# Kernel tuning notes

Hardware: AMD Instinct MI355X
Metric: run time of the kernel (lower is better)

## Reference

```python
"""One inference step (DEPTH layers) of a hybrid causal decoder trunk, run for a prompt group and a sample group that share all weights.

Per layer (pre-RMSNorm, plain residual adds):
  1. parallel head groups on one normalised input h = rmsnorm(x):
     a single combined projection h @ w_in is split column-wise into
       q (8 heads x 64), k, v (2 kv heads x 64)  -> sliding-window GQA (window 128) with per-head sinks and ALiBi
       u (4 channel groups x 128)                -> multi-scale causal pooling mixer (windows 2,4,8,16)
     outputs concatenated -> one output projection w_out
  2. cross-attention (4 heads x 256) into 256 memory tokens
  3. squared-ReLU MLP (hidden 4*D_MODEL)
then one final RMSNorm.

Inputs:
  x_prompt    (BATCH, SEQ, D_MODEL)            positions 0..SEQ-1
  x_sample    (DEC_BATCH, DEC_SEQ, D_MODEL)    positions PAST_LEN..PAST_LEN+DEC_SEQ-1
  cache_win_k (DEPTH, DEC_BATCH, WINDOW, N_KV_HEADS, HEAD_DIM)  k rows of positions PAST_LEN-WINDOW..PAST_LEN-1
  cache_win_v (DEPTH, DEC_BATCH, WINDOW, N_KV_HEADS, HEAD_DIM)
  state_pool  (DEPTH, DEC_BATCH, POOL_HIST, POOL_WIDTH)          pooling-mixer inputs u of positions PAST_LEN-15..PAST_LEN-1
  cache_mem_k (DEPTH, DEC_BATCH, N_MEM, N_CROSS_HEADS, CROSS_HEAD_DIM)
  cache_mem_v (DEPTH, DEC_BATCH, N_MEM, N_CROSS_HEADS, CROSS_HEAD_DIM)
  mem_prompt  (BATCH, N_MEM, D_MODEL)
  weights (leading DEPTH axis except g_final).

Returns the tuple
  (y_prompt      (BATCH, SEQ, D_MODEL),
   y_sample      (DEC_BATCH, DEC_SEQ, D_MODEL),
   win_k_prompt  (DEPTH, BATCH, WINDOW, N_KV_HEADS, HEAD_DIM),
   win_v_prompt  (DEPTH, BATCH, WINDOW, N_KV_HEADS, HEAD_DIM),
   pool_prompt   (DEPTH, BATCH, POOL_HIST, POOL_WIDTH),
   mem_k_prompt  (DEPTH, BATCH, N_MEM, N_CROSS_HEADS, CROSS_HEAD_DIM),
   mem_v_prompt  (DEPTH, BATCH, N_MEM, N_CROSS_HEADS, CROSS_HEAD_DIM),
   win_k_sample  (DEPTH, DEC_BATCH, WINDOW, N_KV_HEADS, HEAD_DIM),
   win_v_sample  (DEPTH, DEC_BATCH, WINDOW, N_KV_HEADS, HEAD_DIM),
   pool_sample   (DEPTH, DEC_BATCH, POOL_HIST, POOL_WIDTH))
"""
import jax, jax.numpy as jnp
from jax import lax

D_MODEL = 1024
BATCH = 4
SEQ = 4096
DEPTH = 1
DEC_BATCH = 128
DEC_SEQ = 8
PAST_LEN = 16384

HEAD_DIM = 64
ATTN_WIDTH = D_MODEL // 2
N_HEADS = ATTN_WIDTH // HEAD_DIM
N_KV_HEADS = N_HEADS // 4
GROUP = N_HEADS // N_KV_HEADS
KV_WIDTH = N_KV_HEADS * HEAD_DIM
WINDOW = 128
BLOCK = WINDOW
POOL_WIDTH = D_MODEL - ATTN_WIDTH
POOL_WINDOWS = (2, 4, 8, 16)
N_POOL_GROUPS = len(POOL_WINDOWS)
POOL_GROUP_WIDTH = POOL_WIDTH // N_POOL_GROUPS
POOL_HIST = max(POOL_WINDOWS) - 1
IN_WIDTH = ATTN_WIDTH + 2 * KV_WIDTH + POOL_WIDTH
N_MEM = 256
N_CROSS_HEADS = 4
CROSS_HEAD_DIM = D_MODEL // N_CROSS_HEADS
D_FF = 4 * D_MODEL
RMS_EPS = 1e-5
NEG_INF = -1e30


def _rmsnorm(x, g):
    xf = x.astype(jnp.float32)
    xf = xf * lax.rsqrt(jnp.mean(xf * xf, axis=-1, keepdims=True) + RMS_EPS)
    return (xf * g.astype(jnp.float32)).astype(x.dtype)


def _alibi_slopes():
    return 2.0 ** (-8.0 * jnp.arange(1, N_HEADS + 1, dtype=jnp.float32) / N_HEADS)


def _mixer_in(x, g_mix, w_in):
    B, L, _ = x.shape
    h = _rmsnorm(x, g_mix)
    proj = h @ w_in
    q = proj[..., :ATTN_WIDTH].reshape(B, L, N_KV_HEADS, GROUP, HEAD_DIM)
    k = proj[..., ATTN_WIDTH:ATTN_WIDTH + KV_WIDTH].reshape(B, L, N_KV_HEADS, HEAD_DIM)
    v = proj[..., ATTN_WIDTH + KV_WIDTH:ATTN_WIDTH + 2 * KV_WIDTH].reshape(B, L, N_KV_HEADS, HEAD_DIM)
    u = proj[..., ATTN_WIDTH + 2 * KV_WIDTH:]
    return q, k, v, u


def _window_probs(scores, qpos, kpos, sinks):
    dist = qpos[..., :, None] - kpos[..., None, :]
    valid = (dist >= 0) & (dist <= WINDOW) & (kpos[..., None, :] >= 0)
    dist = dist[..., None, None, :, :].astype(jnp.float32)
    valid = valid[..., None, None, :, :]
    slopes = _alibi_slopes().reshape(N_KV_HEADS, GROUP, 1, 1)
    logits = jnp.where(valid, scores - slopes * dist, NEG_INF)
    sink = jnp.broadcast_to(sinks.astype(jnp.float32).reshape(N_KV_HEADS, GROUP, 1, 1),
                            logits.shape[:-1] + (1,))
    p = jax.nn.softmax(jnp.concatenate([logits, sink], axis=-1), axis=-1)
    return p[..., :-1]


def _window_attn_prompt(q, k, v, sinks):
    B, S = q.shape[:2]
    nb = S // BLOCK
    qb = q.reshape(B, nb, BLOCK, N_KV_HEADS, GROUP, HEAD_DIM)
    kb = k.reshape(B, nb, BLOCK, N_KV_HEADS, HEAD_DIM)
    vb = v.reshape(B, nb, BLOCK, N_KV_HEADS, HEAD_DIM)
    pad = jnp.zeros_like(kb[:, :1])
    k2 = jnp.concatenate([jnp.concatenate([pad, kb[:, :-1]], axis=1), kb], axis=2)
    v2 = jnp.concatenate([jnp.concatenate([pad, vb[:, :-1]], axis=1), vb], axis=2)
    scores = jnp.einsum('bnqkgd,bnskd->bnkgqs', qb, k2).astype(jnp.float32) * (HEAD_DIM ** -0.5)
    blk = jnp.arange(nb, dtype=jnp.int32)[:, None] * BLOCK
    qpos = blk + jnp.arange(BLOCK, dtype=jnp.int32)[None, :]
    kpos = blk - BLOCK + jnp.arange(2 * BLOCK, dtype=jnp.int32)[None, :]
    p = _window_probs(scores, qpos, kpos, sinks)
    o = jnp.einsum('bnkgqs,bnskd->bnqkgd', p.astype(v.dtype), v2)
    return o.reshape(B, S, ATTN_WIDTH)


def _window_attn_sample(q, k, v, cache_k, cache_v, sinks):
    B, T = q.shape[:2]
    kc = jnp.concatenate([cache_k, k], axis=1)
    vc = jnp.concatenate([cache_v, v], axis=1)
    n_keys = kc.shape[1]
    scores = jnp.einsum('btkgd,bskd->bkgts', q, kc).astype(jnp.float32) * (HEAD_DIM ** -0.5)
    qpos = PAST_LEN + jnp.arange(T, dtype=jnp.int32)
    kpos = PAST_LEN - cache_k.shape[1] + jnp.arange(n_keys, dtype=jnp.int32)
    p = _window_probs(scores, qpos, kpos, sinks)
    o = jnp.einsum('bkgts,bskd->btkgd', p.astype(v.dtype), vc)
    return o.reshape(B, T, ATTN_WIDTH), kc[:, -WINDOW:], vc[:, -WINDOW:]


def _pool_mix(u, u_prev, start_pos, w_pool, pool_scale):
    B, L, _ = u.shape
    full = jnp.concatenate([u_prev, u], axis=1)
    cs = jnp.cumsum(full.astype(jnp.float32), axis=1)
    cs = jnp.pad(cs, ((0, 0), (1, 0), (0, 0)))
    hi = cs[:, POOL_HIST + 1:]
    pos = start_pos + jnp.arange(L, dtype=jnp.int32)
    means = []
    for g, w in enumerate(POOL_WINDOWS):
        ch = slice(g * POOL_GROUP_WIDTH, (g + 1) * POOL_GROUP_WIDTH)
        lo = cs[:, POOL_HIST + 1 - w:POOL_HIST + 1 - w + L, ch]
        cnt = jnp.minimum(pos + 1, w).astype(jnp.float32)[None, :, None]
        means.append((hi[..., ch] - lo) / cnt)
    d = (jnp.concatenate(means, axis=-1) - u.astype(jnp.float32)).astype(u.dtype)
    d = d.reshape(B, L, N_POOL_GROUPS, POOL_GROUP_WIDTH)
    y = jnp.einsum('blgc,gce->blge', d, w_pool).reshape(B, L, POOL_WIDTH)
    return y * pool_scale, full[:, -POOL_HIST:]


def _mem_kv(mem, g_mem, w_ck, w_cv):
    B = mem.shape[0]
    hm = _rmsnorm(mem, g_mem)
    k = (hm @ w_ck).reshape(B, N_MEM, N_CROSS_HEADS, CROSS_HEAD_DIM)
    v = (hm @ w_cv).reshape(B, N_MEM, N_CROSS_HEADS, CROSS_HEAD_DIM)
    return k, v


def _layer_tail(x, attn_o, pool_o, mem_k, mem_v, w_out, g_cross, w_cq, w_co, g_ffn, w_up, w_down):
    B, L, _ = x.shape
    x = x + jnp.concatenate([attn_o, pool_o], axis=-1) @ w_out
    h = _rmsnorm(x, g_cross)
    q = (h @ w_cq).reshape(B, L, N_CROSS_HEADS, CROSS_HEAD_DIM)
    s = jnp.einsum('blhd,bmhd->bhlm', q, mem_k).astype(jnp.float32) * (CROSS_HEAD_DIM ** -0.5)
    p = jax.nn.softmax(s, axis=-1)
    o = jnp.einsum('bhlm,bmhd->blhd', p.astype(mem_v.dtype), mem_v).reshape(B, L, D_MODEL)
    x = x + o @ w_co
    h = _rmsnorm(x, g_ffn)
    x = x + jnp.square(jax.nn.relu(h @ w_up)) @ w_down
    return x


def setup_inputs(seed: int = 0) -> dict:
    key = jax.random.key(seed)
    ks = jax.random.split(key, 26)
    f32 = jnp.float32

    def nrm(k, shape, scale=1.0):
        return jax.random.normal(k, shape, f32) * scale

    def gain(k, shape):
        return 1.0 + 0.05 * jax.random.normal(k, shape, f32)

    return {
        'x_prompt': nrm(ks[0], (BATCH, SEQ, D_MODEL)),
        'x_sample': nrm(ks[1], (DEC_BATCH, DEC_SEQ, D_MODEL)),
        'cache_win_k': nrm(ks[2], (DEPTH, DEC_BATCH, WINDOW, N_KV_HEADS, HEAD_DIM)),
        'cache_win_v': nrm(ks[3], (DEPTH, DEC_BATCH, WINDOW, N_KV_HEADS, HEAD_DIM)),
        'state_pool': nrm(ks[4], (DEPTH, DEC_BATCH, POOL_HIST, POOL_WIDTH)),
        'cache_mem_k': nrm(ks[5], (DEPTH, DEC_BATCH, N_MEM, N_CROSS_HEADS, CROSS_HEAD_DIM)),
        'cache_mem_v': nrm(ks[6], (DEPTH, DEC_BATCH, N_MEM, N_CROSS_HEADS, CROSS_HEAD_DIM)),
        'mem_prompt': nrm(ks[7], (BATCH, N_MEM, D_MODEL)),
        'g_mix': gain(ks[8], (DEPTH, D_MODEL)),
        'w_in': nrm(ks[9], (DEPTH, D_MODEL, IN_WIDTH), D_MODEL ** -0.5),
        'attn_sinks': nrm(ks[10], (DEPTH, N_HEADS)),
        'w_pool': nrm(ks[11], (DEPTH, N_POOL_GROUPS, POOL_GROUP_WIDTH, POOL_GROUP_WIDTH), POOL_GROUP_WIDTH ** -0.5),
        'pool_scale': gain(ks[12], (DEPTH, POOL_WIDTH)),
        'w_out': nrm(ks[13], (DEPTH, D_MODEL, D_MODEL), D_MODEL ** -0.5),
        'g_cross': gain(ks[14], (DEPTH, D_MODEL)),
        'g_mem': gain(ks[15], (DEPTH, D_MODEL)),
        'w_cq': nrm(ks[16], (DEPTH, D_MODEL, D_MODEL), D_MODEL ** -0.5),
        'w_ck': nrm(ks[17], (DEPTH, D_MODEL, D_MODEL), D_MODEL ** -0.5),
        'w_cv': nrm(ks[18], (DEPTH, D_MODEL, D_MODEL), D_MODEL ** -0.5),
        'w_co': nrm(ks[19], (DEPTH, D_MODEL, D_MODEL), D_MODEL ** -0.5),
        'g_ffn': gain(ks[20], (DEPTH, D_MODEL)),
        'w_up': nrm(ks[21], (DEPTH, D_MODEL, D_FF), D_MODEL ** -0.5),
        'w_down': nrm(ks[22], (DEPTH, D_FF, D_MODEL), D_FF ** -0.5),
        'g_final': gain(ks[23], (D_MODEL,)),
    }


def reference(x_prompt, x_sample, cache_win_k, cache_win_v, state_pool, cache_mem_k, cache_mem_v,
              mem_prompt, g_mix, w_in, attn_sinks, w_pool, pool_scale, w_out, g_cross, g_mem,
              w_cq, w_ck, w_cv, w_co, g_ffn, w_up, w_down, g_final):
    xp, xs = x_prompt, x_sample
    wk_p, wv_p, pool_p, mk_p, mv_p = [], [], [], [], []
    wk_s, wv_s, pool_s = [], [], []
    for l in range(DEPTH):
        q, k, v, u = _mixer_in(xp, g_mix[l], w_in[l])
        attn_o = _window_attn_prompt(q, k, v, attn_sinks[l])
        u_prev = jnp.zeros((u.shape[0], POOL_HIST, POOL_WIDTH), u.dtype)
        pool_o, pool_new = _pool_mix(u, u_prev, 0, w_pool[l], pool_scale[l])
        mem_k, mem_v = _mem_kv(mem_prompt, g_mem[l], w_ck[l], w_cv[l])
        xp = _layer_tail(xp, attn_o, pool_o, mem_k, mem_v, w_out[l], g_cross[l], w_cq[l], w_co[l],
                         g_ffn[l], w_up[l], w_down[l])
        wk_p.append(k[:, -WINDOW:])
        wv_p.append(v[:, -WINDOW:])
        pool_p.append(pool_new)
        mk_p.append(mem_k)
        mv_p.append(mem_v)
        q, k, v, u = _mixer_in(xs, g_mix[l], w_in[l])
        attn_o, k_buf, v_buf = _window_attn_sample(q, k, v, cache_win_k[l], cache_win_v[l], attn_sinks[l])
        pool_o, pool_new = _pool_mix(u, state_pool[l], PAST_LEN, w_pool[l], pool_scale[l])
        xs = _layer_tail(xs, attn_o, pool_o, cache_mem_k[l], cache_mem_v[l], w_out[l], g_cross[l],
                         w_cq[l], w_co[l], g_ffn[l], w_up[l], w_down[l])
        wk_s.append(k_buf)
        wv_s.append(v_buf)
        pool_s.append(pool_new)
    y_prompt = _rmsnorm(xp, g_final)
    y_sample = _rmsnorm(xs, g_final)
    return (y_prompt, y_sample,
            jnp.stack(wk_p), jnp.stack(wv_p), jnp.stack(pool_p), jnp.stack(mk_p), jnp.stack(mv_p),
            jnp.stack(wk_s), jnp.stack(wv_s), jnp.stack(pool_s))
```

## Files before the change

kernel.hip:

```cpp
#include <hip/hip_runtime.h>
#include <cstdio>
#include <cstdint>

#ifndef MK_N_LAUNCHES
#define MK_N_LAUNCHES 1
#endif

constexpr int D = 1024, BATCH = 4, SEQ = 4096, DEC_B = 128, DEC_T = 8, PAST = 16384;
constexpr int HD = 64, AW = 512, NH = 8, NKV = 2, KVW = 128, WIN = 128, PW = 512, PHIST = 15, INW = 1280;
constexpr int NMEM = 256, NCH = 4, CHD = 256, DFF = 4096;
constexpr int MP = BATCH * SEQ, MS = DEC_B * DEC_T, M = MP + MS;
constexpr float EPS = 1e-5f;
constexpr float LOG2E = 1.4426950408889634f;

constexpr size_t O_YP = 0, O_YS = O_YP + (size_t)MP * D, O_WKP = O_YS + (size_t)MS * D, O_WVP = O_WKP + (size_t)BATCH * WIN * KVW,
                 O_PP = O_WVP + (size_t)BATCH * WIN * KVW, O_MKP = O_PP + (size_t)BATCH * PHIST * PW, O_MVP = O_MKP + (size_t)BATCH * NMEM * D,
                 O_WKS = O_MVP + (size_t)BATCH * NMEM * D, O_WVS = O_WKS + (size_t)DEC_B * WIN * KVW, O_PS = O_WVS + (size_t)DEC_B * WIN * KVW,
                 O_END = O_PS + (size_t)DEC_B * PHIST * PW;
static_assert(O_END == 25262080, "output size");

constexpr size_t MiB = 1u << 20;
constexpr size_t WS_CTL = 0, CTL_ZERO_BYTES = 1 * MiB;
constexpr size_t WS_WIN = 5 * MiB;
constexpr size_t WS_WCKV = 8 * MiB;
constexpr size_t WS_WO2 = 12 * MiB;
constexpr size_t WS_WCQ = 14 * MiB, WS_WCO = 16 * MiB;
constexpr size_t WS_WUP = 18 * MiB;
constexpr size_t WS_WDN = 26 * MiB;
constexpr size_t WS_HM = 34 * MiB;
constexpr size_t WS_MK = 36 * MiB, WS_MV = 38 * MiB;
constexpr size_t WS_MVT = 40 * MiB;
constexpr size_t WS_XN0 = 42 * MiB;
constexpr size_t WS_Q = 76 * MiB;
constexpr size_t WS_K = 93 * MiB, WS_V = 98 * MiB;
constexpr size_t WS_U = 103 * MiB;
constexpr size_t WS_A2 = 120 * MiB;
constexpr size_t WS_XB = 154 * MiB;
constexpr size_t WS_CQ = 188 * MiB;
constexpr size_t WS_OC = 222 * MiB;
constexpr size_t WS_P = 256 * MiB;
constexpr size_t WS_H = 288 * MiB;
constexpr size_t WS_END = 424 * MiB;
constexpr int CW_BAR = 4096;
constexpr size_t WS_RSS = 1 * MiB;
constexpr size_t RSS_BYTES = (size_t)M * 16 * 4;

constexpr int LDS_BYTES = 147456;
constexpr int NTHREADS = 512, NWAVES = 8;

typedef unsigned short bf16_t;
typedef short bf16x8 __attribute__((ext_vector_type(8)));
typedef float f32x4 __attribute__((ext_vector_type(4)));
typedef unsigned u32x2 __attribute__((ext_vector_type(2)));
typedef unsigned u32x4 __attribute__((ext_vector_type(4)));
#define LAS __attribute__((address_space(3)))

__device__ __forceinline__ unsigned f2bf(float f) { unsigned u = __builtin_bit_cast(unsigned, f); return (u + 0x7fffu + ((u >> 16) & 1u)) >> 16; }
__device__ __forceinline__ unsigned pk2(float lo, float hi) { return f2bf(lo) | (f2bf(hi) << 16); }
__device__ __forceinline__ float bf2f(bf16_t h) { return __builtin_bit_cast(float, (unsigned)h << 16); }
__device__ __forceinline__ float wave_sum(float v) {
#pragma unroll
    for (int o = 1; o < 64; o <<= 1) v += __shfl_xor(v, o);
    return v;
}
__device__ __forceinline__ float wave_max(float v) {
#pragma unroll
    for (int o = 1; o < 64; o <<= 1) v = fmaxf(v, __shfl_xor(v, o));
    return v;
}

__device__ __forceinline__ float rstd_from_slots(const float* rss, int row) {
    const f32x4* p = (const f32x4*)(rss + (size_t)row * 16); const f32x4 a = p[0], b = p[1], c = p[2], d = p[3];
    const float s = ((a[0] + a[1]) + (a[2] + a[3])) + ((b[0] + b[1]) + (b[2] + b[3])) + ((c[0] + c[1]) + (c[2] + c[3])) + ((d[0] + d[1]) + (d[2] + d[3]));
    return rsqrtf(s * (1.0f / D) + EPS);
}
#define XB_TMO      128
#define XB_XCNT(j)  (256  + 64 * (j))
#define XB_XSUB(j)  (1280 + 64 * (j))
#define XB_XGEN(j)  (2304 + 64 * (j))
#define XB_TOP      3328
#define XB_TOPGEN   3392
#define XCD_BAR_WORDS 3456
#define XB_SPIN_CAP (1u << 18)
__device__ __forceinline__ unsigned xb_ld(unsigned* p)              { return __hip_atomic_load(p, __ATOMIC_RELAXED, __HIP_MEMORY_SCOPE_AGENT); }
__device__ __forceinline__ unsigned xb_add(unsigned* p, unsigned v) { return __hip_atomic_fetch_add(p, v, __ATOMIC_RELAXED, __HIP_MEMORY_SCOPE_AGENT); }
__device__ __forceinline__ unsigned xb_xcc_id() { return (unsigned)__builtin_amdgcn_s_getreg((3 << 11) | 20) & 0xFu; }
#define XB_SPIN(cond, bar) do { unsigned _sp = 0; while (cond) { __builtin_amdgcn_s_sleep(1); \
    if ((++_sp & 255u) == 0u) { if (xb_ld(&(bar)[XB_TMO])) break; if (_sp > XB_SPIN_CAP) { atomicAdd(&(bar)[XB_TMO], 1u); break; } } } } while (0)
struct XcdBarrier { unsigned* bar; unsigned x; volatile LAS unsigned* st; };
__device__ __forceinline__ XcdBarrier xcd_barrier_post(unsigned* bar, volatile LAS unsigned* st) {
    XcdBarrier b; b.bar = bar; b.x = xb_xcc_id(); b.st = st;
    if (threadIdx.x == 0) (void)xb_add(&bar[XB_XCNT(b.x)], 1u);
    return b;
}
__device__ __forceinline__ void xcd_barrier_complete(unsigned* bar, unsigned x, unsigned& nloc, unsigned& nx) {
    const unsigned G = gridDim.x * gridDim.y * gridDim.z;
    unsigned sum, cnt, mine, sp = 0u;
    for (;;) {
        sum = 0u; cnt = 0u; mine = 0u;
#pragma unroll
        for (unsigned j = 0; j < 16; ++j) { const unsigned c = xb_ld(&bar[XB_XCNT(j)]); sum += c; cnt += (c > 0u) ? 1u : 0u; mine = (j == x) ? c : mine; }
        if (sum == G) break;
        __builtin_amdgcn_s_sleep(1);
        if ((++sp & 255u) == 0u) { if (xb_ld(&bar[XB_TMO])) break; if (sp > XB_SPIN_CAP) { atomicAdd(&bar[XB_TMO], 1u); break; } }
    }
    nloc = mine > 0u ? mine : 1u; nx = cnt > 0u ? cnt : 1u;
}
__device__ __forceinline__ void xcd_barrier(const XcdBarrier& b) {
    asm volatile("s_waitcnt vmcnt(0)" ::: "memory");
    __syncthreads();
    if (threadIdx.x == 0) {
        unsigned* bar = b.bar;
        __builtin_amdgcn_s_waitcnt(0);
        unsigned nloc = b.st[0], nx = b.st[1];
        if (nloc == 0u) { xcd_barrier_complete(bar, b.x, nloc, nx); b.st[0] = nloc; b.st[1] = nx; }
        const unsigned old = xb_add(&bar[XB_XSUB(b.x)], 1u);
        const unsigned gen = old / nloc;
        if (old + 1u == (gen + 1u) * nloc) {
            __builtin_amdgcn_fence(__ATOMIC_RELEASE, "agent");
            asm volatile("s_waitcnt vmcnt(0)" ::: "memory");
            const unsigned og = xb_add(&bar[XB_TOP], 1u);
            const unsigned tg = og / nx;
            if (og + 1u == (tg + 1u) * nx) xb_add(&bar[XB_TOPGEN], 1u);
            else XB_SPIN(xb_ld(&bar[XB_TOPGEN]) == tg, bar);
            __builtin_amdgcn_fence(__ATOMIC_ACQUIRE, "agent");
            xb_add(&bar[XB_XGEN(b.x)], 1u);
            asm volatile("s_waitcnt vmcnt(0)" ::: "memory");
        } else {
            XB_SPIN(xb_ld(&bar[XB_XGEN(b.x)]) == gen, bar);
            __builtin_amdgcn_fence(__ATOMIC_ACQUIRE, "agent");
            asm volatile("s_waitcnt vmcnt(0)" ::: "memory");
        }
    }
    __syncthreads();
}

struct Args {
    const float *x_prompt, *x_sample, *cache_win_k, *cache_win_v, *state_pool, *cache_mem_k, *cache_mem_v, *mem_prompt;
    const float *g_mix, *w_in, *attn_sinks, *w_pool, *pool_scale, *w_out, *g_cross, *g_mem, *w_cq, *w_ck, *w_cv, *w_co, *g_ffn, *w_up, *w_down, *g_final;
    float* out; unsigned char* ws; int ph_lo, ph_hi;
};

template <class Epi>
__device__ __forceinline__ void gemm_naive(const bf16_t* A, int lda, const bf16_t* Bt, int ldb, int Mr, int N, int K, const Epi& epi) {
    const int wid = threadIdx.x >> 6, lane = threadIdx.x & 63, wr = wid >> 2, wc = wid & 3, fr = lane & 15, fq = lane >> 4;
    const int tn_n = N / 256, ntiles = (Mr / 128) * tn_n;
    for (int t = blockIdx.x; t < ntiles; t += gridDim.x) {
        const int tm = t / tn_n, tn = t % tn_n;
        const int r0 = tm * 128 + wr * 64, c0 = tn * 256 + wc * 64;
        f32x4 acc[4][4];
#pragma unroll
        for (int i = 0; i < 4; ++i)
#pragma unroll
            for (int j = 0; j < 4; ++j) acc[i][j] = (f32x4){0.f, 0.f, 0.f, 0.f};
        const bf16_t* ap = A + (size_t)(r0 + fr) * lda + fq * 8;
        const bf16_t* bp = Bt + (size_t)(c0 + fr) * ldb + fq * 8;
        for (int k0 = 0; k0 < K; k0 += 32) {
            bf16x8 a[4], b[4];
#pragma unroll
            for (int i = 0; i < 4; ++i) a[i] = *(const bf16x8*)(ap + (size_t)(i * 16) * lda + k0);
#pragma unroll
            for (int j = 0; j < 4; ++j) b[j] = *(const bf16x8*)(bp + (size_t)(j * 16) * ldb + k0);
#pragma unroll
            for (int i = 0; i < 4; ++i)
#pragma unroll
                for (int j = 0; j < 4; ++j) acc[i][j] = __builtin_amdgcn_mfma_f32_16x16x32_bf16(b[j], a[i], acc[i][j], 0, 0, 0);
        }
        epi(acc, r0 + fr, c0 + 4 * fq, fq);
    }
}

struct EpiProj {
    bf16_t *Q, *Kb, *Vb, *U; float* out;
    __device__ __forceinline__ void operator()(const f32x4 (&acc)[4][4], int row0, int col0, int) const {
#pragma unroll
        for (int i = 0; i < 4; ++i) {
            const int row = row0 + 16 * i;
            const bool samp = row >= MP;
            int b, t; if (!samp) { b = row / SEQ; t = row % SEQ; } else { b = (row - MP) / DEC_T; t = (row - MP) % DEC_T; }
#pragma unroll
            for (int j = 0; j < 4; ++j) {
                const int col = col0 + 16 * j; const f32x4 v = acc[i][j];
                if (col < AW) {
                    const float s = 0.125f * LOG2E;
                    *(u32x2*)(Q + (size_t)row * AW + col) = (u32x2){pk2(v[0] * s, v[1] * s), pk2(v[2] * s, v[3] * s)};
                } else if (col < AW + 2 * KVW) {
                    const bool isv = col >= AW + KVW; const int c = col - AW - (isv ? KVW : 0);
                    *(u32x2*)((isv ? Vb : Kb) + (size_t)row * KVW + c) = (u32x2){pk2(v[0], v[1]), pk2(v[2], v[3])};
                    if (!samp) { if (t >= SEQ - WIN) *(f32x4*)(out + (isv ? O_WVP : O_WKP) + ((size_t)b * WIN + (t - (SEQ - WIN))) * KVW + c) = v; }
                    else *(f32x4*)(out + (isv ? O_WVS : O_WKS) + ((size_t)b * WIN + (WIN - DEC_T + t)) * KVW + c) = v;
                } else {
                    const int c = col - AW - 2 * KVW;
                    *(u32x2*)(U + (size_t)row * PW + c) = (u32x2){pk2(v[0], v[1]), pk2(v[2], v[3])};
                    if (!samp) { if (t >= SEQ - PHIST) *(f32x4*)(out + O_PP + ((size_t)b * PHIST + (t - (SEQ - PHIST))) * PW + c) = v; }
                    else *(f32x4*)(out + O_PS + ((size_t)b * PHIST + (PHIST - DEC_T + t)) * PW + c) = v;
                }
            }
        }
    }
};
struct EpiMemKV {
    bf16_t *MK, *MV; float* out;
    __device__ __forceinline__ void operator()(const f32x4 (&acc)[4][4], int row0, int col0, int) const {
#pragma unroll
        for (int i = 0; i < 4; ++i)
#pragma unroll
            for (int j = 0; j < 4; ++j) {
                const int row = row0 + 16 * i, col = col0 + 16 * j; const f32x4 v = acc[i][j];
                const bool isv = col >= D; const int c = col - (isv ? D : 0);
                *(f32x4*)(out + (isv ? O_MVP : O_MKP) + (size_t)row * D + c) = v;
                *(u32x2*)((isv ? MV : MK) + (size_t)row * D + c) = (u32x2){pk2(v[0], v[1]), pk2(v[2], v[3])};
            }
    }
};
struct EpiResid {
    const float* base; float* X; bf16_t* XB; float* rss;
    __device__ __forceinline__ void operator()(const f32x4 (&acc)[4][4], int row0, int col0, int fq) const {
#pragma unroll
        for (int i = 0; i < 4; ++i) {
            const int row = row0 + 16 * i; float s = 0.f;
#pragma unroll
            for (int j = 0; j < 4; ++j) {
                const int col = col0 + 16 * j;
                const f32x4 v = *(const f32x4*)(base + (size_t)row * D + col) + acc[i][j];
                *(f32x4*)(X + (size_t)row * D + col) = v;
                if (XB) *(u32x2*)(XB + (size_t)row * D + col) = (u32x2){pk2(v[0], v[1]), pk2(v[2], v[3])};
                s += (v[0] * v[0] + v[1] * v[1]) + (v[2] * v[2] + v[3] * v[3]);
            }
            s += __shfl_xor(s, 16); s += __shfl_xor(s, 32);
            if (fq == 0) atomicAdd(rss + row, s);
        }
    }
};
template <int ACT>
struct EpiRowScale {
    bf16_t* O; int ldo; const float* rss; float scale;
    __device__ __forceinline__ void operator()(const f32x4 (&acc)[4][4], int row0, int col0, int) const {
#pragma unroll
        for (int i = 0; i < 4; ++i) {
            const int row = row0 + 16 * i; const float rs = rsqrtf(rss[row] * (1.0f / D) + EPS);
#pragma unroll
            for (int j = 0; j < 4; ++j) {
                const int col = col0 + 16 * j; f32x4 v = acc[i][j] * rs;
                if (ACT == 1) {
#pragma unroll
                    for (int e = 0; e < 4; ++e) { const float r = fmaxf(v[e], 0.f); v[e] = r * r; }
                }
                v = v * scale;
                *(u32x2*)(O + (size_t)row * ldo + col) = (u32x2){pk2(v[0], v[1]), pk2(v[2], v[3])};
            }
        }
    }
};


namespace pg8 {
constexpr int BM = 256, BK = 64, HALF = 128, HTB = HALF * BK * 2, STAGE_BYTES = 8 * HTB, NXCD = 8, WGM = 8;
__host__ __device__ __forceinline__ int lds_byte(int r, int c) { const int st = (r >> 4) * 2 + (c >> 5), rr = r & 15, cc = c & 31, ob = rr * 64 + cc * 2; return st * 1024 + (ob ^ (((ob >> 9) & 1) << 5)); }
__host__ __device__ __forceinline__ void stage_rc(int b, int& R, int& C) { const int st = b / 1024, sb = b % 1024, swz = sb ^ (((sb >> 9) & 1) << 5); R = (st >> 1) * 16 + swz / 64; C = (st & 1) * 32 + (swz % 64) / 2; }
__host__ __device__ __forceinline__ int perm32(int rho) { const int n = rho >> 4, i = rho & 15; return 8 * (i >> 2) + 4 * n + (i & 3); }

struct Unit { const char* a; const char* b; int pm, pn, kind; };
struct Seg { const bf16_t* A; const bf16_t* B; int nM, nN, kind; };
template <int NSEG> struct SegOrder {
    Seg s[NSEG]; int G, c; size_t pa, pb;
    __device__ __forceinline__ bool next(int i, Unit& u) const {
        long L = (long)i * G + c;
#pragma unroll
        for (int k = 0; k < NSEG; ++k) {
            const int nM = s[k].nM, nN = s[k].nN, nwg = nM * nN;
            if (L < nwg) {
                int wgid = (int)L; { const int q = nwg / NXCD, r = nwg % NXCD, xcd = wgid % NXCD, off = wgid / NXCD; wgid = (xcd < r ? xcd * (q + 1) : r * (q + 1) + (xcd - r) * q) + off; }
                const int nig = WGM * nN, gid = wgid / nig, fm = gid * WGM, gsz = (nM - fm) < WGM ? (nM - fm) : WGM;
                u.pm = fm + ((wgid % nig) % gsz); u.pn = (wgid % nig) / gsz; u.kind = s[k].kind;
                u.a = (const char*)s[k].A + (size_t)u.pm * pa; u.b = (const char*)s[k].B + (size_t)u.pn * pb; return true;
            }
            L -= nwg;
        }
        return false;
    }
};
__device__ __forceinline__ unsigned cvt_pk_bf16(float lo, float hi) { unsigned r; asm volatile("v_cvt_pk_bf16_f32 %0, %1, %2" : "=v"(r) : "v"(lo), "v"(hi)); return r; }
__device__ __forceinline__ u32x4 pack8(const f32x4 v0, const f32x4 v1) { u32x4 w; w.x = cvt_pk_bf16(v0[0], v0[1]); w.y = cvt_pk_bf16(v0[2], v0[3]); w.z = cvt_pk_bf16(v1[0], v1[1]); w.w = cvt_pk_bf16(v1[2], v1[3]); return w; }

template <class Epi, class Sched, bool ALIGN_EPI, bool SP2>
__device__ __forceinline__ void gemm_phase(LAS unsigned char* lds, const int lda, const int ldb, const int K, const Sched& S, const Epi& E) {
    int tid_ = threadIdx.x; asm volatile("" : "+v"(tid_));
    const int tid = tid_, wid = __builtin_amdgcn_readfirstlane(tid >> 6), lane = tid & 63, wr = wid >> 2, wc = wid & 3, fr = lane & 15, fq = lane >> 4;
    const int nt = K / BK;
    unsigned voffA[2], voffB[2];
#pragma unroll
    for (int i = 0; i < 2; ++i) { int R, C; stage_rc(tid * 16 + i * 8192, R, C); const int Rb = Epi::PERM ? ((R & ~31) + perm32(R & 31)) : R;
        voffA[i] = (unsigned)(R * lda + C) * 2u; voffB[i] = (unsigned)(Rb * ldb + C) * 2u; }
    const size_t kstep = (size_t)(BK * 2);
    const size_t hstepA = (size_t)HALF * lda * 2, hstepB = (size_t)HALF * ldb * 2;
    const unsigned ldsw = (unsigned)wid * 1024u;
    const int aoff = lds_byte(wr * 64 + fr, fq * 8), boff = lds_byte(wc * 32 + fr, fq * 8);
#define PG8_SA(b, h) (((b) * 2 + (h)) * HTB)
#define PG8_SB(b, h) ((4 + (b) * 2 + (h)) * HTB)
#define PG8_STAGE(bufoff, gbase, voff) do { _Pragma("unroll") for (int _i = 0; _i < 2; ++_i) \
        __builtin_amdgcn_global_load_lds((const unsigned*)((const char*)(gbase) + (voff)[_i]), (LAS unsigned*)(lds + (bufoff) + ldsw + _i * 8192), 16, 0, 0); } while (0)
#define PG8_LDA(dst, b, h) do { _Pragma("unroll") for (int m = 0; m < 4; ++m) _Pragma("unroll") for (int k = 0; k < 2; ++k) dst[m][k] = *(const LAS bf16x8*)(lds + PG8_SA(b, h) + aoff + m * 2048 + k * 1024); } while (0)
#define PG8_LDB(dst, b, h) do { _Pragma("unroll") for (int n = 0; n < 2; ++n) _Pragma("unroll") for (int k = 0; k < 2; ++k) dst[n][k] = *(const LAS bf16x8*)(lds + PG8_SB(b, h) + boff + n * 2048 + k * 1024); } while (0)
#define PG8_MMA(ai, bj, At, Bt) do { __builtin_amdgcn_s_setprio(1); _Pragma("unroll") for (int m = 0; m < 4; ++m) _Pragma("unroll") for (int n = 0; n < 2; ++n) _Pragma("unroll") for (int k = 0; k < 2; ++k) \
        acc[ai][bj][m][n] = __builtin_amdgcn_mfma_f32_16x16x32_bf16(Bt[n][k], At[m][k], acc[ai][bj][m][n], 0, 0, 0); __builtin_amdgcn_s_setprio(0); } while (0)
#define PG8_WAIT_V(n) asm volatile("s_waitcnt vmcnt(" #n ")" ::: "memory")
#define PG8_WAIT_L(n) asm volatile("s_waitcnt lgkmcnt(" #n ")" ::: "memory")
#define PG8_BAR __builtin_amdgcn_s_barrier()
#define PG8_SCHED __builtin_amdgcn_sched_barrier(0)
    Unit cur, nxt; int ui = 0;
    if (!S.next(0, cur)) return;
    f32x4 acc[2][2][4][2];
#pragma unroll
    for (int a = 0; a < 2; ++a)
#pragma unroll
        for (int b = 0; b < 2; ++b)
#pragma unroll
            for (int m = 0; m < 4; ++m)
#pragma unroll
                for (int n = 0; n < 2; ++n) acc[a][b][m][n] = (f32x4){0.f, 0.f, 0.f, 0.f};
    bf16x8 At[4][2], B0[2][2], B1[2][2];
    const char* cA = cur.a; const char* cB = cur.b;
    if constexpr (SP2) {
        PG8_STAGE(PG8_SB(0, 0), cB, voffB); PG8_STAGE(PG8_SB(0, 1), cB + hstepB, voffB); PG8_STAGE(PG8_SA(0, 0), cA, voffA); PG8_STAGE(PG8_SA(0, 1), cA + hstepA, voffA);
        if (wr == 1) PG8_BAR;
        PG8_WAIT_V(2); PG8_BAR;
        PG8_STAGE(PG8_SB(1, 0), cB + kstep, voffB); PG8_STAGE(PG8_SA(1, 0), cA + kstep, voffA); PG8_STAGE(PG8_SB(1, 1), cB + hstepB + kstep, voffB);
        PG8_WAIT_V(6); PG8_BAR;
    } else {
        PG8_STAGE(PG8_SB(0, 0), cB, voffB); PG8_STAGE(PG8_SA(0, 0), cA, voffA); PG8_STAGE(PG8_SB(0, 1), cB + hstepB, voffB); PG8_STAGE(PG8_SA(0, 1), cA + hstepA, voffA);
        if (wr == 1) PG8_BAR;
        PG8_WAIT_V(4); PG8_BAR;
        PG8_STAGE(PG8_SB(1, 0), cB + kstep, voffB); PG8_STAGE(PG8_SA(1, 0), cA + kstep, voffA); PG8_STAGE(PG8_SB(1, 1), cB + hstepB + kstep, voffB);
        PG8_WAIT_V(6); PG8_BAR;
    }
    for (;;) {
        const bool has_next = S.next(ui + 1, nxt);
        const char* nA = has_next ? nxt.a : cA; const char* nB = has_next ? nxt.b : cB;
        for (int t = 0; t < nt; t += 2) {
            const bool last = (t == nt - 2);
            const char* a1 = cA + (size_t)(t + 1) * kstep;
            const char* a2 = last ? nA : cA + (size_t)(t + 2) * kstep; const char* b2 = last ? nB : cB + (size_t)(t + 2) * kstep;
            const char* a3 = a2 + kstep; const char* b3 = b2 + kstep;
            if constexpr (SP2) {
            PG8_LDB(B0, 0, 0); PG8_LDB(B1, 0, 1); PG8_SCHED; PG8_LDA(At, 0, 0); PG8_STAGE(PG8_SA(1, 1), a1 + hstepA, voffA);
            PG8_WAIT_V(8); PG8_WAIT_L(0); PG8_BAR; PG8_MMA(0, 0, At, B0); PG8_MMA(0, 1, At, B1); PG8_BAR; PG8_SCHED;
            PG8_LDA(At, 0, 1); PG8_STAGE(PG8_SB(0, 0), b2, voffB); PG8_STAGE(PG8_SB(0, 1), b2 + hstepB, voffB); PG8_STAGE(PG8_SA(0, 0), a2, voffA);
            PG8_WAIT_V(8); PG8_WAIT_L(0); PG8_BAR; PG8_MMA(1, 0, At, B0); PG8_MMA(1, 1, At, B1); PG8_BAR; PG8_SCHED;
            PG8_LDB(B0, 1, 0); PG8_LDB(B1, 1, 1); PG8_SCHED; PG8_LDA(At, 1, 0); PG8_STAGE(PG8_SA(0, 1), a2 + hstepA, voffA);
            PG8_WAIT_V(8); PG8_WAIT_L(0); PG8_BAR; PG8_MMA(0, 0, At, B0); PG8_MMA(0, 1, At, B1); PG8_BAR; PG8_SCHED;
            PG8_LDA(At, 1, 1); PG8_STAGE(PG8_SB(1, 0), b3, voffB); PG8_STAGE(PG8_SB(1, 1), b3 + hstepB, voffB); PG8_STAGE(PG8_SA(1, 0), a3, voffA);
            PG8_WAIT_V(8); PG8_WAIT_L(0); PG8_BAR; PG8_MMA(1, 0, At, B0); PG8_MMA(1, 1, At, B1); PG8_BAR; PG8_SCHED;
            } else {
            PG8_LDB(B0, 0, 0); PG8_SCHED; PG8_LDA(At, 0, 0); PG8_STAGE(PG8_SA(1, 1), a1 + hstepA, voffA);
            PG8_WAIT_L(8); PG8_BAR; PG8_WAIT_L(0); PG8_MMA(0, 0, At, B0); PG8_BAR; PG8_SCHED;
            PG8_LDB(B1, 0, 1); PG8_STAGE(PG8_SB(0, 0), b2, voffB);
            PG8_BAR; PG8_WAIT_L(0); PG8_MMA(0, 1, At, B1); PG8_BAR;
            PG8_LDA(At, 0, 1); PG8_STAGE(PG8_SA(0, 0), a2, voffA);
            PG8_BAR; PG8_WAIT_L(0); PG8_MMA(1, 0, At, B0); PG8_BAR; PG8_SCHED;
            PG8_STAGE(PG8_SB(0, 1), b2 + hstepB, voffB);
            PG8_WAIT_V(6); PG8_BAR; PG8_MMA(1, 1, At, B1); PG8_BAR;
            PG8_LDB(B0, 1, 0); PG8_SCHED; PG8_LDA(At, 1, 0); PG8_STAGE(PG8_SA(0, 1), a2 + hstepA, voffA);
            PG8_WAIT_L(8); PG8_BAR; PG8_WAIT_L(0); PG8_MMA(0, 0, At, B0); PG8_BAR; PG8_SCHED;
            PG8_LDB(B1, 1, 1); PG8_STAGE(PG8_SB(1, 0), b3, voffB);
            PG8_BAR; PG8_WAIT_L(0); PG8_MMA(0, 1, At, B1); PG8_BAR;
            PG8_LDA(At, 1, 1); PG8_STAGE(PG8_SA(1, 0), a3, voffA);
            PG8_BAR; PG8_WAIT_L(0); PG8_MMA(1, 0, At, B0); PG8_BAR; PG8_SCHED;
            PG8_STAGE(PG8_SB(1, 1), b3 + hstepB, voffB);
            PG8_WAIT_V(6); PG8_BAR; PG8_MMA(1, 1, At, B1); PG8_BAR;
            }
        }
        if constexpr (ALIGN_EPI) { if (wr == 0) PG8_BAR; }
        if constexpr (!Epi::AFTER_DRAIN) { E(acc, cur, wr, wc, fr, fq); }
        if (!has_next) break;
#pragma unroll
        for (int a = 0; a < 2; ++a)
#pragma unroll
            for (int b = 0; b < 2; ++b)
#pragma unroll
                for (int m = 0; m < 4; ++m)
#pragma unroll
                    for (int n = 0; n < 2; ++n) acc[a][b][m][n] = (f32x4){0.f, 0.f, 0.f, 0.f};
        cur = nxt; cA = nA; cB = nB; ++ui;
        if constexpr (ALIGN_EPI) { if (wr == 1) PG8_BAR; }
    }
    PG8_WAIT_V(0);
    if constexpr (!ALIGN_EPI) { if (wr == 0) PG8_BAR; }
    PG8_BAR;
    if constexpr (Epi::AFTER_DRAIN) { E.fused(acc, cur, wr, wc, fr, fq, lds, wid, lane); }
#undef PG8_SA
#undef PG8_SB
#undef PG8_STAGE
#undef PG8_LDA
#undef PG8_LDB
#undef PG8_MMA
#undef PG8_WAIT_V
#undef PG8_WAIT_L
#undef PG8_BAR
#undef PG8_SCHED
}

struct EpiP1 {
    static constexpr bool PERM = true, AFTER_DRAIN = false;
    bf16_t *Q, *Kb, *Vb, *U, *MK, *MV, *MVt; float* out;
    __device__ __forceinline__ void operator()(const f32x4 (&acc)[2][2][4][2], const Unit& u, int wr, int wc, int fr, int fq) const {
        const int cl = wc * 32 + 8 * fq;
        if (u.kind == 0) {
            const bool samp = u.pm >= MP / 256;
#pragma unroll
            for (int ai = 0; ai < 2; ++ai)
#pragma unroll
                for (int m = 0; m < 4; ++m) {
                    const int row = u.pm * 256 + ai * 128 + wr * 64 + m * 16 + fr;
                    int b, t; if (!samp) { b = row / SEQ; t = row % SEQ; } else { b = (row - MP) / DEC_T; t = (row - MP) % DEC_T; }
#pragma unroll
                    for (int bj = 0; bj < 2; ++bj) {
                        const f32x4 v0 = acc[ai][bj][m][0], v1 = acc[ai][bj][m][1];
                        if (u.pn < 2) { const float s = 0.125f * LOG2E; *(u32x4*)(Q + (size_t)row * AW + u.pn * 256 + bj * 128 + cl) = pack8(v0 * s, v1 * s); }
                        else if (u.pn == 2) {
                            *(u32x4*)((bj ? Vb : Kb) + (size_t)row * KVW + cl) = pack8(v0, v1);
                            float* o = nullptr;
                            if (!samp) { if (t >= SEQ - WIN) o = out + (bj ? O_WVP : O_WKP) + ((size_t)b * WIN + (t - (SEQ - WIN))) * KVW + cl; }
                            else o = out + (bj ? O_WVS : O_WKS) + ((size_t)b * WIN + (WIN - DEC_T + t)) * KVW + cl;
                            if (o) { *(f32x4*)o = v0; *(f32x4*)(o + 4) = v1; }
                        } else {
                            const int c = (u.pn - 3) * 256 + bj * 128 + cl;
                            *(u32x4*)(U + (size_t)row * PW + c) = pack8(v0, v1);
                            float* o = nullptr;
                            if (!samp) { if (t >= SEQ - PHIST) o = out + O_PP + ((size_t)b * PHIST + (t - (SEQ - PHIST))) * PW + c; }
                            else o = out + O_PS + ((size_t)b * PHIST + (PHIST - DEC_T + t)) * PW + c;
                            if (o) { *(f32x4*)o = v0; *(f32x4*)(o + 4) = v1; }
                        }
                    }
                }
        } else if (u.kind == 1) {
            const bool isv = u.pn >= 4;
#pragma unroll
            for (int ai = 0; ai < 2; ++ai)
#pragma unroll
                for (int m = 0; m < 4; ++m) {
                    const int row = u.pm * 256 + ai * 128 + wr * 64 + m * 16 + fr;
#pragma unroll
                    for (int bj = 0; bj < 2; ++bj) {
                        const f32x4 v0 = acc[ai][bj][m][0], v1 = acc[ai][bj][m][1];
                        const int c = (u.pn & 3) * 256 + bj * 128 + cl;
                        float* o = out + (isv ? O_MVP : O_MKP) + (size_t)row * D + c; *(f32x4*)o = v0; *(f32x4*)(o + 4) = v1;
                        *(u32x4*)((isv ? MV : MK) + (size_t)row * D + c) = pack8(v0, v1);
                    }
                }
        } else {
#pragma unroll
            for (int ai = 0; ai < 2; ++ai)
#pragma unroll
                for (int m = 0; m < 4; ++m) {
                    const int dd = u.pm * 256 + ai * 128 + wr * 64 + m * 16 + fr;
#pragma unroll
                    for (int bj = 0; bj < 2; ++bj) *(u32x4*)(MVt + ((size_t)u.pn * D + dd) * NMEM + bj * 128 + cl) = pack8(acc[ai][bj][m][0], acc[ai][bj][m][1]);
                }
        }
    }
};
struct EpiResidG {
    static constexpr bool PERM = true, AFTER_DRAIN = false;
    const float* baseP; const float* baseS; float* X; bf16_t* XB; float* rss;
    __device__ __forceinline__ void operator()(const f32x4 (&acc)[2][2][4][2], const Unit& u, int wr, int wc, int fr, int fq) const {
        const float* base = u.pm >= MP / 256 ? baseS : baseP;
        const int col0 = u.pn * 256 + wc * 32 + 8 * fq;
#pragma unroll
        for (int ai = 0; ai < 2; ++ai)
#pragma unroll
            for (int m = 0; m < 4; ++m) {
                const int row = u.pm * 256 + ai * 128 + wr * 64 + m * 16 + fr; float s = 0.f;
#pragma unroll
                for (int bj = 0; bj < 2; ++bj) {
                    const size_t off = (size_t)row * D + col0 + bj * 128;
                    const f32x4 v0 = *(const f32x4*)(base + off) + acc[ai][bj][m][0], v1 = *(const f32x4*)(base + off + 4) + acc[ai][bj][m][1];
                    *(f32x4*)(X + off) = v0; *(f32x4*)(X + off + 4) = v1;
                    if (XB) *(u32x4*)(XB + off) = pack8(v0, v1);
                    s += ((v0[0] * v0[0] + v0[1] * v0[1]) + (v0[2] * v0[2] + v0[3] * v0[3])) + ((v1[0] * v1[0] + v1[1] * v1[1]) + (v1[2] * v1[2] + v1[3] * v1[3]));
                }
                s += __shfl_xor(s, 16); s += __shfl_xor(s, 32);
                if (fq == 0) rss[(size_t)row * 16 + u.pn * 4 + wc] = s;
            }
    }
};
template <int ACT>
struct EpiRowScaleG {
    static constexpr bool PERM = true, AFTER_DRAIN = false;
    bf16_t* O; int ldo; const float* rss; float scale;
    __device__ __forceinline__ void operator()(const f32x4 (&acc)[2][2][4][2], const Unit& u, int wr, int wc, int fr, int fq) const {
        const int col0 = u.pn * 256 + wc * 32 + 8 * fq;
#pragma unroll
        for (int ai = 0; ai < 2; ++ai)
#pragma unroll
            for (int m = 0; m < 4; ++m) {
                const int row = u.pm * 256 + ai * 128 + wr * 64 + m * 16 + fr;
                const float rs = rstd_from_slots(rss, row);
#pragma unroll
                for (int bj = 0; bj < 2; ++bj) {
                    f32x4 v0 = acc[ai][bj][m][0] * rs, v1 = acc[ai][bj][m][1] * rs;
                    if (ACT == 1) {
#pragma unroll
                        for (int e = 0; e < 4; ++e) { const float r0 = fmaxf(v0[e], 0.f), r1 = fmaxf(v1[e], 0.f); v0[e] = r0 * r0; v1[e] = r1 * r1; }
                    }
                    *(u32x4*)(O + (size_t)row * ldo + col0 + bj * 128) = pack8(v0 * scale, v1 * scale);
                }
            }
    }
};

struct OneUnit { Unit u; __device__ __forceinline__ bool next(int i, Unit& o) const { if (i != 0) return false; o = u; return true; } };
struct EpiSoftmaxP {
    static constexpr bool PERM = true, AFTER_DRAIN = true;
    bf16_t* P;
    __device__ __forceinline__ void fused(f32x4 (&acc)[2][2][4][2], const Unit& u, int wr, int wc, int fr, int fq, LAS unsigned char* lds, int wid, int lane) const {
        LAS float* Pm = (LAS float*)lds; LAS float* Ps = Pm + 1024;
#pragma unroll
        for (int ai = 0; ai < 2; ++ai)
#pragma unroll
            for (int m = 0; m < 4; ++m) {
                float mx = -3.0e38f;
#pragma unroll
                for (int bj = 0; bj < 2; ++bj)
#pragma unroll
                    for (int n = 0; n < 2; ++n) { const f32x4 x = acc[ai][bj][m][n]; mx = fmaxf(mx, fmaxf(fmaxf(x[0], x[1]), fmaxf(x[2], x[3]))); }
                mx = fmaxf(mx, __shfl_xor(mx, 16)); mx = fmaxf(mx, __shfl_xor(mx, 32));
                if (fq == 0) Pm[(ai * 128 + wr * 64 + m * 16 + fr) * 4 + wc] = mx;
            }
        asm volatile("s_waitcnt lgkmcnt(0)" ::: "memory"); __builtin_amdgcn_s_barrier(); asm volatile("" ::: "memory");
#pragma unroll
        for (int ai = 0; ai < 2; ++ai)
#pragma unroll
            for (int m = 0; m < 4; ++m) {
                const int rl = ai * 128 + wr * 64 + m * 16 + fr;
                const f32x4 pm4 = *(const LAS f32x4*)(Pm + rl * 4); const float mr = fmaxf(fmaxf(pm4[0], pm4[1]), fmaxf(pm4[2], pm4[3]));
                float s = 0.f;
#pragma unroll
                for (int bj = 0; bj < 2; ++bj)
#pragma unroll
                    for (int n = 0; n < 2; ++n) { f32x4 x = acc[ai][bj][m][n];
#pragma unroll
                        for (int e = 0; e < 4; ++e) { x[e] = __builtin_amdgcn_exp2f(x[e] - mr); s += x[e]; }
                        acc[ai][bj][m][n] = x; }
                s += __shfl_xor(s, 16); s += __shfl_xor(s, 32);
                if (fq == 0) Ps[rl * 4 + wc] = s;
            }
        asm volatile("s_waitcnt lgkmcnt(0)" ::: "memory"); __builtin_amdgcn_s_barrier(); asm volatile("" ::: "memory");
#pragma unroll
        for (int ai = 0; ai < 2; ++ai)
#pragma unroll
            for (int m = 0; m < 4; ++m) {
                const int rl = ai * 128 + wr * 64 + m * 16 + fr;
                const f32x4 ps4 = *(const LAS f32x4*)(Ps + rl * 4); const float inv = 1.0f / ((ps4[0] + ps4[1]) + (ps4[2] + ps4[3]));
#pragma unroll
                for (int bj = 0; bj < 2; ++bj)
                    *(u32x4*)(P + (size_t)(u.pm * 256 + rl) * D + u.pn * 256 + bj * 128 + wc * 32 + 8 * fq) = pack8(acc[ai][bj][m][0] * inv, acc[ai][bj][m][1] * inv);
            }
    }
};
struct EpiStoreBf16 {
    static constexpr bool PERM = true, AFTER_DRAIN = false;
    bf16_t* O;
    __device__ __forceinline__ void operator()(const f32x4 (&acc)[2][2][4][2], const Unit& u, int wr, int wc, int fr, int fq) const {
#pragma unroll
        for (int ai = 0; ai < 2; ++ai)
#pragma unroll
            for (int m = 0; m < 4; ++m) {
                const int row = u.pm * 256 + ai * 128 + wr * 64 + m * 16 + fr;
#pragma unroll
                for (int bj = 0; bj < 2; ++bj) *(u32x4*)(O + (size_t)row * D + u.pn * 256 + bj * 128 + wc * 32 + 8 * fq) = pack8(acc[ai][bj][m][0], acc[ai][bj][m][1]);
            }
    }
};
}


template <class Epi>
__device__ __forceinline__ void gemm_mini(const bf16_t* __restrict__ A, int lda, const bf16_t* __restrict__ Bt, int ldb, int Mr, int N, int K, LAS unsigned char* lds, const Epi& epi) {
    int tid_ = threadIdx.x; asm volatile("" : "+v"(tid_));
    const int tid = tid_, lane = tid & 63, wid = __builtin_amdgcn_readfirstlane(tid >> 6), fr = lane & 15, fq = lane >> 4;
    const int tn_n = N / 64, ntiles = (Mr / 64) * tn_n, ks = K / 8;
    LAS float* red = (LAS float*)lds;
    for (int t = blockIdx.x; t < ntiles; t += gridDim.x) {
        const int tm = t / tn_n, tn = t % tn_n, r0 = tm * 64, c0 = tn * 64;
        f32x4 acc[4][4];
#pragma unroll
        for (int i = 0; i < 4; ++i)
#pragma unroll
            for (int j = 0; j < 4; ++j) acc[i][j] = (f32x4){0.f, 0.f, 0.f, 0.f};
        const bf16_t* ap = A + (size_t)(r0 + fr) * lda + wid * ks + fq * 8;
        const bf16_t* bp = Bt + (size_t)(c0 + fr) * ldb + wid * ks + fq * 8;
#pragma unroll 4
        for (int k0 = 0; k0 < ks; k0 += 32) {
            bf16x8 a[4], b[4];
#pragma unroll
            for (int i = 0; i < 4; ++i) a[i] = *(const bf16x8*)(ap + (size_t)(i * 16) * lda + k0);
#pragma unroll
            for (int j = 0; j < 4; ++j) b[j] = *(const bf16x8*)(bp + (size_t)(j * 16) * ldb + k0);
#pragma unroll
            for (int i = 0; i < 4; ++i)
#pragma unroll
                for (int j = 0; j < 4; ++j) acc[i][j] = __builtin_amdgcn_mfma_f32_16x16x32_bf16(b[j], a[i], acc[i][j], 0, 0, 0);
        }
#pragma unroll
        for (int i = 0; i < 4; ++i)
#pragma unroll
            for (int j = 0; j < 4; ++j) *(LAS f32x4*)(red + (wid * 64 + 16 * i + fr) * 68 + 16 * j + 4 * fq) = acc[i][j];
        __syncthreads();
        const int row = tid >> 3, c8 = (tid & 7) * 8;
        f32x4 v0 = (f32x4){0.f, 0.f, 0.f, 0.f}, v1 = v0;
#pragma unroll
        for (int w = 0; w < 8; ++w) { v0 += *(const LAS f32x4*)(red + (w * 64 + row) * 68 + c8); v1 += *(const LAS f32x4*)(red + (w * 64 + row) * 68 + c8 + 4); }
        epi(r0 + row, c0 + c8, v0, v1, tn);
        __syncthreads();
    }
}
struct MiniResid {
    const float* base; float* X; bf16_t* XB; float* rss;
    __device__ __forceinline__ void operator()(int row, int col, f32x4 v0, f32x4 v1, int tn) const {
        const size_t off = (size_t)row * D + col;
        v0 += *(const f32x4*)(base + off); v1 += *(const f32x4*)(base + off + 4);
        *(f32x4*)(X + off) = v0; *(f32x4*)(X + off + 4) = v1;
        if (XB) *(u32x4*)(XB + off) = pg8::pack8(v0, v1);
        float s = ((v0[0] * v0[0] + v0[1] * v0[1]) + (v0[2] * v0[2] + v0[3] * v0[3])) + ((v1[0] * v1[0] + v1[1] * v1[1]) + (v1[2] * v1[2] + v1[3] * v1[3]));
        s += __shfl_xor(s, 1); s += __shfl_xor(s, 2); s += __shfl_xor(s, 4);
        if ((threadIdx.x & 7) == 0) rss[(size_t)row * 16 + tn] = s;
    }
};
template <int ACT> struct MiniRowScale {
    bf16_t* O; int ldo; const float* rss; float scale;
    __device__ __forceinline__ void operator()(int row, int col, f32x4 v0, f32x4 v1, int) const {
        const float rs = rstd_from_slots(rss, row); v0 = v0 * rs; v1 = v1 * rs;
        if (ACT == 1) {
#pragma unroll
            for (int e = 0; e < 4; ++e) { const float r0 = fmaxf(v0[e], 0.f), r1 = fmaxf(v1[e], 0.f); v0[e] = r0 * r0; v1[e] = r1 * r1; }
        }
        *(u32x4*)(O + (size_t)row * ldo + col) = pg8::pack8(v0 * scale, v1 * scale);
    }
};

__device__ __forceinline__ void conv_weight(const float* W, const float* g, int K, int N, bf16_t* Wt, size_t gt, size_t GT) {
    for (size_t i = gt; i < (size_t)K * N; i += GT) { const int k = (int)(i / N), n = (int)(i % N); Wt[(size_t)n * K + k] = (bf16_t)f2bf(W[i] * (g ? g[k] : 1.f)); }
}
__device__ __forceinline__ void p0_transpose_item(const float* __restrict__ W, const float* __restrict__ g, int N, bf16_t* WT, int ldk, LAS float* scr, int item, int lane) {
    const int nblk = N / 32, kb = item / nblk, nb = item % nblk, k0 = 64 * kb, n0 = 32 * nb;
#pragma unroll 8
    for (int i = 0; i < 32; ++i) { const int kk = 2 * i + (lane >> 5); scr[kk * 33 + (lane & 31)] = W[(size_t)(k0 + kk) * N + n0 + (lane & 31)] * (g ? g[k0 + kk] : 1.0f); }
    asm volatile("s_waitcnt lgkmcnt(0)" ::: "memory");
    const int c = lane & 7;
#pragma unroll
    for (int j = 0; j < 4; ++j) { const int n = (lane >> 3) + 8 * j; const LAS float* s = scr + (8 * c) * 33 + n;
        u32x4 o; o.x = pk2(s[0 * 33], s[1 * 33]); o.y = pk2(s[2 * 33], s[3 * 33]); o.z = pk2(s[4 * 33], s[5 * 33]); o.w = pk2(s[6 * 33], s[7 * 33]);
        *(u32x4*)(WT + (size_t)(n0 + n) * ldk + k0 + 8 * c) = o; }
    asm volatile("s_waitcnt lgkmcnt(0)" ::: "memory");
}
__device__ __forceinline__ void norm_rows(const float* X, bf16_t* O, int rows, int gw, int NGW, int lane) {
    for (int r = gw; r < rows; r += NGW) {
        const f32x4* xr = (const f32x4*)(X + (size_t)r * D) + lane; f32x4 v[4]; float s = 0.f;
#pragma unroll
        for (int j = 0; j < 4; ++j) { v[j] = xr[64 * j]; s += (v[j][0] * v[j][0] + v[j][1] * v[j][1]) + (v[j][2] * v[j][2] + v[j][3] * v[j][3]); }
        const float rs = rsqrtf(wave_sum(s) * (1.f / D) + EPS);
        u32x2* o = (u32x2*)(O + (size_t)r * D) + lane;
#pragma unroll
        for (int j = 0; j < 4; ++j) o[64 * j] = (u32x2){pk2(v[j][0] * rs, v[j][1] * rs), pk2(v[j][2] * rs, v[j][3] * rs)};
    }
}


__device__ __forceinline__ void cross_sample_pair(const float* __restrict__ mk, const float* __restrict__ mv, const bf16_t* __restrict__ CQ, bf16_t* OC, int task0, int ntask, LAS unsigned char* lds) {
    int tid_ = threadIdx.x; asm volatile("" : "+v"(tid_));
    const int tid = tid_, lane = tid & 63, wave = __builtin_amdgcn_readfirstlane(tid >> 6), tk = wave >> 2, mq = wave & 3;
    const int task = task0 + tk; const bool live = task < ntask;
    const int b = (live ? task : 0) / NCH, h = (live ? task : 0) % NCH;
    const int t16 = lane & 15, dq = lane >> 4;
    LAS float* pl = (LAS float*)(lds + wave * 2048);
    LAS float* op = (LAS float*)(lds + 16384 + (tk * 4 + mq) * 8192);
    LAS float* st = (LAS float*)(lds + 81920);
    if (live) {
        bf16x8 qf[8];
#pragma unroll
        for (int ds = 0; ds < 8; ++ds) {
            u32x4 w = (u32x4){0u, 0u, 0u, 0u};
            if (t16 < DEC_T) w = *(const u32x4*)(CQ + (size_t)(MP + b * DEC_T + t16) * D + h * CHD + ds * 32 + dq * 8);
            qf[ds] = __builtin_bit_cast(bf16x8, w);
        }
        f32x4 s[4];
        const float* kb = mk + (((size_t)b * NMEM + mq * 64 + t16) * NCH + h) * CHD + dq * 8;
#pragma unroll
        for (int mt = 0; mt < 4; ++mt) {
            f32x4 kv[16];
#pragma unroll
            for (int ds = 0; ds < 8; ++ds) { const float* p = kb + (size_t)(mt * 16) * NCH * CHD + ds * 32; kv[2 * ds] = *(const f32x4*)p; kv[2 * ds + 1] = *(const f32x4*)(p + 4); }
            f32x4 acc = (f32x4){0.f, 0.f, 0.f, 0.f};
#pragma unroll
            for (int ds = 0; ds < 8; ++ds) acc = __builtin_amdgcn_mfma_f32_16x16x32_bf16(__builtin_bit_cast(bf16x8, pg8::pack8(kv[2 * ds], kv[2 * ds + 1])), qf[ds], acc, 0, 0, 0);
            s[mt] = acc;
        }
        float mx = -3.0e38f;
#pragma unroll
        for (int mt = 0; mt < 4; ++mt) mx = fmaxf(mx, fmaxf(fmaxf(s[mt][0], s[mt][1]), fmaxf(s[mt][2], s[mt][3])));
        mx = fmaxf(mx, __shfl_xor(mx, 16)); mx = fmaxf(mx, __shfl_xor(mx, 32));
        float sum = 0.f;
#pragma unroll
        for (int mt = 0; mt < 4; ++mt)
#pragma unroll
            for (int e = 0; e < 4; ++e) { const float p = __builtin_amdgcn_exp2f(s[mt][e] - mx); sum += p; if (t16 < DEC_T) pl[(mt * 16 + dq * 4 + e) * 8 + t16] = p; }
        sum += __shfl_xor(sum, 16); sum += __shfl_xor(sum, 32);
        if (lane < DEC_T) { st[((tk * 4 + mq) * 8 + lane) * 2] = mx; st[((tk * 4 + mq) * 8 + lane) * 2 + 1] = sum; }
        asm volatile("s_waitcnt lgkmcnt(0)" ::: "memory");
        f32x4 o[8];
#pragma unroll
        for (int t = 0; t < 8; ++t) o[t] = (f32x4){0.f, 0.f, 0.f, 0.f};
        const float* vb = mv + (((size_t)b * NMEM + mq * 64) * NCH + h) * CHD + lane * 4;
#pragma unroll 8
        for (int ml = 0; ml < 64; ++ml) {
            const f32x4 v = *(const f32x4*)(vb + (size_t)ml * NCH * CHD);
            const f32x4 p0 = *(const LAS f32x4*)(pl + ml * 8), p1 = *(const LAS f32x4*)(pl + ml * 8 + 4);
            o[0] += v * p0[0]; o[1] += v * p0[1]; o[2] += v * p0[2]; o[3] += v * p0[3];
            o[4] += v * p1[0]; o[5] += v * p1[1]; o[6] += v * p1[2]; o[7] += v * p1[3];
        }
#pragma unroll
        for (int t = 0; t < 8; ++t) *(LAS f32x4*)(op + t * 256 + lane * 4) = o[t];
    }
    __syncthreads();
    if (live) {
#pragma unroll
        for (int tt = 0; tt < 2; ++tt) {
            const int t = 2 * mq + tt; float m4[4], l4[4]; float M4 = -3.0e38f;
#pragma unroll
            for (int q = 0; q < 4; ++q) { m4[q] = st[((tk * 4 + q) * 8 + t) * 2]; l4[q] = st[((tk * 4 + q) * 8 + t) * 2 + 1]; M4 = fmaxf(M4, m4[q]); }
            float Ls = 0.f; f32x4 o = (f32x4){0.f, 0.f, 0.f, 0.f};
#pragma unroll
            for (int q = 0; q < 4; ++q) { const float f = __builtin_amdgcn_exp2f(m4[q] - M4); Ls += l4[q] * f; o += *(const LAS f32x4*)((LAS float*)(lds + 16384 + (tk * 4 + q) * 8192) + t * 256 + lane * 4) * f; }
            const float il = 1.0f / Ls;
            *(u32x2*)(OC + (size_t)(MP + b * DEC_T + t) * D + h * CHD + lane * 4) = (u32x2){pg8::cvt_pk_bf16(o[0] * il, o[1] * il), pg8::cvt_pk_bf16(o[2] * il, o[3] * il)};
        }
    }
    __syncthreads();
}


typedef float f32x16 __attribute__((ext_vector_type(16)));
typedef short v4i16_t __attribute__((ext_vector_type(4)));
__device__ __forceinline__ int crow(int r, int hi) { return (r & 3) + 8 * (r >> 2) + 4 * hi; }
__device__ __forceinline__ void win_attn_unit(const bf16_t* __restrict__ Qb, const bf16_t* __restrict__ Kb, const bf16_t* __restrict__ Vb, bf16_t* A2, const float* __restrict__ sinks, int unit, LAS unsigned char* lds) {
    int tid_ = threadIdx.x; asm volatile("" : "+v"(tid_));
    const int tid = tid_, lane = tid & 63, wid = __builtin_amdgcn_readfirstlane(tid >> 6), r32 = lane & 31, hi = lane >> 5;
    const int jb = unit & 63, kvh = (unit >> 6) & 1, b = unit >> 7;
    const int q0 = jb * 64, kp0 = q0 - 128;
    const size_t rowb = (size_t)b * SEQ;
#pragma unroll
    for (int tt = 0; tt < 3; ++tt) {
        const int kpos = kp0 + tt * 64 + lane, kr = kpos < 0 ? 0 : kpos;
        const u32x4 kx = *(const u32x4*)(Kb + (rowb + kr) * KVW + kvh * HD + wid * 8);
        const u32x4 vx = *(const u32x4*)(Vb + (rowb + kr) * KVW + kvh * HD + wid * 8);
        *(LAS u32x4*)(lds + tt * 8192 + wid * 1024 + lane * 16) = kx;
        *(LAS u32x4*)(lds + 24576 + tt * 8192 + (wid >> 2) * 4096 + (lane >> 4) * 1024 + (lane & 15) * 64 + (wid & 3) * 16) = vx;
    }
    const int g = wid >> 1, sb = wid & 1, h = kvh * 4 + g;
    const bf16_t* Qw = Qb + (rowb + q0 + sb * 32 + r32) * AW + h * HD;
    bf16x8 qr[4];
#pragma unroll
    for (int d0 = 0; d0 < 4; ++d0) qr[d0] = *(const bf16x8*)(Qw + d0 * 16 + hi * 8);
    __syncthreads();
    f32x16 p[3][2];
#pragma unroll
    for (int tt = 0; tt < 3; ++tt) {
        const LAS unsigned char* kb = lds + tt * 8192 + hi * 1024 + r32 * 16;
        f32x16 a0 = {}, a1 = {};
#pragma unroll
        for (int d0 = 0; d0 < 4; ++d0) {
            const bf16x8 b0 = *(const LAS bf16x8*)(kb + d0 * 2048), b1 = *(const LAS bf16x8*)(kb + d0 * 2048 + 512);
            a0 = __builtin_amdgcn_mfma_f32_32x32x16_bf16(b0, qr[d0], a0, 0, 0, 0); a1 = __builtin_amdgcn_mfma_f32_32x32x16_bf16(b1, qr[d0], a1, 0, 0, 0);
        }
        p[tt][0] = a0; p[tt][1] = a1;
    }
    const float slope = __builtin_amdgcn_exp2f(-(float)(h + 1)) * LOG2E, sink = sinks[h] * LOG2E;
    const int qrel = 128 + sb * 32 + r32;
    float mx = sink;
#pragma unroll
    for (int tt = 0; tt < 3; ++tt)
#pragma unroll
        for (int pp = 0; pp < 2; ++pp)
#pragma unroll
            for (int r = 0; r < 16; ++r) {
                const int krel = 64 * tt + 32 * pp + crow(r, hi), dist = qrel - krel;
                const bool valid = dist >= 0 && dist <= WIN && kp0 + krel >= 0;
                const float s = valid ? p[tt][pp][r] - slope * (float)dist : -3.0e38f;
                p[tt][pp][r] = s; mx = fmaxf(mx, s);
            }
    mx = fmaxf(mx, __shfl_xor(mx, 32));
    float l = 0.f;
#pragma unroll
    for (int tt = 0; tt < 3; ++tt)
#pragma unroll
        for (int pp = 0; pp < 2; ++pp)
#pragma unroll
            for (int r = 0; r < 16; ++r) { const float e = __builtin_amdgcn_exp2f(p[tt][pp][r] - mx); p[tt][pp][r] = e; l += e; }
    l += __shfl_xor(l, 32); l += __builtin_amdgcn_exp2f(sink - mx);
    LAS float* wsf = (LAS float*)(lds + 49152 + wid * 256);
    if (hi == 0) wsf[r32] = l;
    f32x16 o[2] = {{}, {}};
    const LAS unsigned char* vp0 = lds + 24576 + ((lane >> 4) & 1) * 32 + (lane & 3) * 8 + (4 * hi + ((lane & 15) >> 2)) * 64;
#pragma unroll
    for (int tt = 0; tt < 3; ++tt)
#pragma unroll
        for (int ks = 0; ks < 4; ++ks) {
            const f32x16& ps = p[tt][ks >> 1]; const int r0 = 8 * (ks & 1);
            u32x4 pw; pw.x = pg8::cvt_pk_bf16(ps[r0], ps[r0 + 1]); pw.y = pg8::cvt_pk_bf16(ps[r0 + 2], ps[r0 + 3]); pw.z = pg8::cvt_pk_bf16(ps[r0 + 4], ps[r0 + 5]); pw.w = pg8::cvt_pk_bf16(ps[r0 + 6], ps[r0 + 7]);
            const bf16x8 pa = __builtin_bit_cast(bf16x8, pw);
#pragma unroll
            for (int d0 = 0; d0 < 2; ++d0) {
                const LAS unsigned char* vp = vp0 + tt * 8192 + d0 * 4096 + ks * 1024;
                const v4i16_t lo = __builtin_amdgcn_ds_read_tr16_b64_v4i16((LAS v4i16_t*)vp), hh = __builtin_amdgcn_ds_read_tr16_b64_v4i16((LAS v4i16_t*)(vp + 512));
                const bf16x8 vf = (bf16x8){lo[0], lo[1], lo[2], lo[3], hh[0], hh[1], hh[2], hh[3]};
                o[d0] = __builtin_amdgcn_mfma_f32_32x32x16_bf16(pa, vf, o[d0], 0, 0, 0);
            }
        }
    asm volatile("s_waitcnt lgkmcnt(0)" ::: "memory");
    LAS bf16_t* stg = (LAS bf16_t*)(lds + 51200 + wid * 4096);
#pragma unroll
    for (int r = 0; r < 16; ++r) {
        const int orow = crow(r, hi); const float il = 1.0f / wsf[orow];
        stg[orow * 64 + r32] = (bf16_t)f2bf(o[0][r] * il); stg[orow * 64 + 32 + r32] = (bf16_t)f2bf(o[1][r] * il);
    }
    asm volatile("s_waitcnt lgkmcnt(0)" ::: "memory");
    bf16_t* Ow = A2 + (rowb + q0 + sb * 32) * D + h * HD;
#pragma unroll
    for (int i = 0; i < 4; ++i) { const int row = i * 8 + (lane >> 3), ch = lane & 7; *(u32x4*)(Ow + (size_t)row * D + ch * 8) = *(const LAS u32x4*)(stg + row * 64 + ch * 8); }
    __syncthreads();
}
__device__ __forceinline__ void win_attn_sample(const bf16_t* __restrict__ Qb, const bf16_t* __restrict__ Kb, const bf16_t* __restrict__ Vb, const float* __restrict__ ck, const float* __restrict__ cv,
                                                bf16_t* A2, const float* __restrict__ sinks, int task, LAS float* pl, int lane) {
    const int h = task & 7, t = (task >> 3) & 7, b = task >> 6, kvh = h >> 2, row = MP + b * DEC_T + t;
    float q[HD];
    { const u32x4* qp = (const u32x4*)(Qb + (size_t)row * AW + h * HD);
#pragma unroll
      for (int c = 0; c < 8; ++c) { const u32x4 w = qp[c];
#pragma unroll
          for (int e = 0; e < 4; ++e) { q[c * 8 + 2 * e] = __builtin_bit_cast(float, w[e] << 16); q[c * 8 + 2 * e + 1] = __builtin_bit_cast(float, w[e] & 0xffff0000u); } } }
    const float slope = __builtin_amdgcn_exp2f(-(float)(h + 1)) * LOG2E, sink = sinks[h] * LOG2E;
    float sv[3]; float mx = sink;
#pragma unroll
    for (int k = 0; k < 3; ++k) {
        const int i = lane + 64 * k; float s = -3.0e38f;
        if (i <= WIN) {
            float acc = 0.f;
            if (i > t) { const f32x4* kp = (const f32x4*)(ck + ((size_t)b * WIN + (WIN + t - i)) * KVW + kvh * HD);
#pragma unroll
                for (int c = 0; c < 16; ++c) { const f32x4 w = kp[c]; acc += q[4 * c] * w[0] + q[4 * c + 1] * w[1] + q[4 * c + 2] * w[2] + q[4 * c + 3] * w[3]; } }
            else { const u32x4* kp = (const u32x4*)(Kb + (size_t)(row - i) * KVW + kvh * HD);
#pragma unroll
                for (int c = 0; c < 8; ++c) { const u32x4 w = kp[c];
#pragma unroll
                    for (int e = 0; e < 4; ++e) acc += q[c * 8 + 2 * e] * __builtin_bit_cast(float, w[e] << 16) + q[c * 8 + 2 * e + 1] * __builtin_bit_cast(float, w[e] & 0xffff0000u); } }
            s = acc - slope * (float)i;
        }
        sv[k] = s; mx = fmaxf(mx, s);
    }
    mx = wave_max(mx);
    float l = 0.f;
#pragma unroll
    for (int k = 0; k < 3; ++k) { const int i = lane + 64 * k; const float e = (i <= WIN) ? __builtin_amdgcn_exp2f(sv[k] - mx) : 0.f; l += e; if (i <= WIN) pl[i] = e; }
    l = wave_sum(l) + __builtin_amdgcn_exp2f(sink - mx);
    asm volatile("s_waitcnt lgkmcnt(0)" ::: "memory");
    float o = 0.f;
    for (int i = 0; i <= t; ++i) o += pl[i] * bf2f(Vb[(size_t)(row - i) * KVW + kvh * HD + lane]);
    const float* vc = cv + ((size_t)b * WIN) * KVW + kvh * HD + lane;
#pragma unroll 8
    for (int j = t; j < WIN; ++j) o += pl[WIN + t - j] * vc[(size_t)j * KVW];
    A2[(size_t)row * D + h * HD + lane] = (bf16_t)f2bf(o / l);
    asm volatile("s_waitcnt lgkmcnt(0)" ::: "memory");
}
__device__ __forceinline__ void pool_diff(const bf16_t* __restrict__ Ub, const float* __restrict__ sp, bf16_t* A2, size_t gt, size_t GT) {
    for (size_t task = gt; task < (size_t)M * (PW / 8); task += GT) {
        const int row = (int)(task / (PW / 8)), c0 = (int)(task % (PW / 8)) * 8, w = 2 << (c0 / 128);
        float s[8]; float cur[8];
#pragma unroll
        for (int e = 0; e < 8; ++e) s[e] = 0.f;
        const bool samp = row >= MP; int nb, t, b = 0;
        if (!samp) { t = row % SEQ; nb = t + 1 < w ? t + 1 : w; } else { b = (row - MP) / DEC_T; t = (row - MP) % DEC_T; nb = t + 1 < w ? t + 1 : w; }
        for (int i = 0; i < nb; ++i) { const u32x4 x = *(const u32x4*)(Ub + (size_t)(row - i) * PW + c0);
#pragma unroll
            for (int e = 0; e < 4; ++e) { const float lo = __builtin_bit_cast(float, x[e] << 16), hh = __builtin_bit_cast(float, x[e] & 0xffff0000u); s[2 * e] += lo; s[2 * e + 1] += hh; if (i == 0) { cur[2 * e] = lo; cur[2 * e + 1] = hh; } } }
        float cnt = (float)nb;
        if (samp) { for (int i = nb; i < w; ++i) { const float* p = sp + ((size_t)b * PHIST + (PHIST + t - i)) * PW + c0; const f32x4 x0 = *(const f32x4*)p, x1 = *(const f32x4*)(p + 4);
#pragma unroll
                for (int e = 0; e < 4; ++e) { s[e] += x0[e]; s[4 + e] += x1[e]; } } cnt = (float)w; }
        const float ic = 1.0f / cnt;
        *(u32x4*)(A2 + (size_t)row * D + AW + c0) = (u32x4){pk2(s[0] * ic - cur[0], s[1] * ic - cur[1]), pk2(s[2] * ic - cur[2], s[3] * ic - cur[3]), pk2(s[4] * ic - cur[4], s[5] * ic - cur[5]), pk2(s[6] * ic - cur[6], s[7] * ic - cur[7])};
    }
}

__global__ void __launch_bounds__(NTHREADS, 2) fwd(Args a) {
    extern __shared__ __attribute__((aligned(16))) unsigned char lds[];
    const int tid = threadIdx.x, lane = tid & 63, wave = tid >> 6;
    const int G = gridDim.x, bx = blockIdx.x;
    const size_t gt = (size_t)bx * NTHREADS + tid, GT = (size_t)G * NTHREADS;
    const int gw = bx * NWAVES + wave, NGW = G * NWAVES;
    unsigned char* ws = a.ws;
    unsigned* ctl = (unsigned*)(ws + WS_CTL);
    float* rss1 = (float*)(ws + WS_RSS); float* rss2 = (float*)(ws + WS_RSS + RSS_BYTES); float* rss3 = (float*)(ws + WS_RSS + 2 * RSS_BYTES);
    bf16_t* Win_t = (bf16_t*)(ws + WS_WIN); bf16_t* Wckv_t = (bf16_t*)(ws + WS_WCKV); bf16_t* Wo2_t = (bf16_t*)(ws + WS_WO2);
    bf16_t* Wcq_t = (bf16_t*)(ws + WS_WCQ); bf16_t* Wco_t = (bf16_t*)(ws + WS_WCO); bf16_t* Wup_t = (bf16_t*)(ws + WS_WUP); bf16_t* Wdn_t = (bf16_t*)(ws + WS_WDN);
    bf16_t* HM = (bf16_t*)(ws + WS_HM); bf16_t* MK = (bf16_t*)(ws + WS_MK); bf16_t* MV = (bf16_t*)(ws + WS_MV); bf16_t* MVt = (bf16_t*)(ws + WS_MVT);
    LAS unsigned char* L = (LAS unsigned char*)lds;
    bf16_t* XN0 = (bf16_t*)(ws + WS_XN0); bf16_t* Qb = (bf16_t*)(ws + WS_Q); bf16_t* Kb = (bf16_t*)(ws + WS_K); bf16_t* Vb = (bf16_t*)(ws + WS_V); bf16_t* Ub = (bf16_t*)(ws + WS_U);
    bf16_t* A2 = (bf16_t*)(ws + WS_A2); bf16_t* XB = (bf16_t*)(ws + WS_XB); bf16_t* CQ = (bf16_t*)(ws + WS_CQ); bf16_t* OC = (bf16_t*)(ws + WS_OC); bf16_t* Hb = (bf16_t*)(ws + WS_H);
    float* X = a.out;

    volatile LAS unsigned* MISC = (volatile LAS unsigned*)((LAS unsigned char*)lds + (LDS_BYTES - 256));
    if (tid < 32) MISC[tid] = 0u;
    __syncthreads();
    XcdBarrier bar; bar.bar = ctl + CW_BAR; bar.x = 0; bar.st = nullptr;
    if (MK_N_LAUNCHES == 1) bar = xcd_barrier_post(ctl + CW_BAR, MISC + 8);
    const int lo = a.ph_lo, hi = a.ph_hi;
#ifndef PHASE_MASK
#define PHASE_MASK 0x3ff
#endif
#define IN(k) (((PHASE_MASK >> (k)) & 1) && lo <= (k) && (k) < hi)
#ifndef REPEAT_MASK
#define REPEAT_MASK 0
#endif
#define REPS(k) for (int rep_ = 0; rep_ < (((REPEAT_MASK >> (k)) & 1) ? 2 : 1); ++rep_)
#define SEAM(k) do { if (IN(k) && IN((k) + 1)) xcd_barrier(bar); } while (0)

    if (IN(0)) {
        {
            LAS float* scr = (LAS float*)(L + wave * 16384);
            constexpr int I_IN = (D / 64) * (INW / 32), I_SQ = (D / 64) * (D / 32), I_O = (AW / 64) * (D / 32), I_UP = (D / 64) * (DFF / 32), I_DN = (DFF / 64) * (D / 32);
            constexpr int NITEMS = I_IN + 4 * I_SQ + I_O + I_UP + I_DN;
            for (int it = gw; it < NITEMS; it += NGW) {
                int r = it;
                if (r < I_UP) { p0_transpose_item(a.w_up, a.g_ffn, DFF, Wup_t, D, scr, r, lane); continue; } r -= I_UP;
                if (r < I_DN) { p0_transpose_item(a.w_down, nullptr, D, Wdn_t, DFF, scr, r, lane); continue; } r -= I_DN;
                if (r < I_IN) { p0_transpose_item(a.w_in, a.g_mix, INW, Win_t, D, scr, r, lane); continue; } r -= I_IN;
                if (r < I_SQ) { p0_transpose_item(a.w_ck, a.g_mem, D, Wckv_t, D, scr, r, lane); continue; } r -= I_SQ;
                if (r < I_SQ) { p0_transpose_item(a.w_cv, a.g_mem, D, Wckv_t + (size_t)D * D, D, scr, r, lane); continue; } r -= I_SQ;
                if (r < I_SQ) { p0_transpose_item(a.w_cq, a.g_cross, D, Wcq_t, D, scr, r, lane); continue; } r -= I_SQ;
                if (r < I_SQ) { p0_transpose_item(a.w_co, nullptr, D, Wco_t, D, scr, r, lane); continue; } r -= I_SQ;
                p0_transpose_item(a.w_out, nullptr, D, Wo2_t, D, scr, r, lane);
            }
        }
        for (size_t i = gt; i < (size_t)PW * D; i += GT) {
            const int cc = (int)(i / D), n = (int)(i % D), g = cc / 128, c = cc % 128; float s = 0.f;
            for (int e = 0; e < 128; ++e) s += a.w_pool[((size_t)g * 128 + c) * 128 + e] * a.pool_scale[g * 128 + e] * a.w_out[(size_t)(AW + g * 128 + e) * D + n];
            Wo2_t[(size_t)n * D + AW + cc] = (bf16_t)f2bf(s);
        }
        norm_rows(a.x_prompt, XN0, MP, gw, NGW, lane);
        norm_rows(a.x_sample, XN0 + (size_t)MP * D, MS, gw, NGW, lane);
        norm_rows(a.mem_prompt, HM, BATCH * NMEM, gw, NGW, lane);
        for (size_t i = gt; i < (size_t)DEC_B * (WIN - DEC_T) * KVW; i += GT) {
            const int b = (int)(i / ((WIN - DEC_T) * KVW)), r = (int)(i % ((WIN - DEC_T) * KVW));
            a.out[O_WKS + (size_t)b * WIN * KVW + r] = a.cache_win_k[(size_t)b * WIN * KVW + DEC_T * KVW + r];
            a.out[O_WVS + (size_t)b * WIN * KVW + r] = a.cache_win_v[(size_t)b * WIN * KVW + DEC_T * KVW + r];
        }
        for (size_t i = gt; i < (size_t)DEC_B * (PHIST - DEC_T) * PW; i += GT) {
            const int b = (int)(i / ((PHIST - DEC_T) * PW)), r = (int)(i % ((PHIST - DEC_T) * PW));
            a.out[O_PS + (size_t)b * PHIST * PW + r] = a.state_pool[(size_t)b * PHIST * PW + DEC_T * PW + r];
        }
    }
    SEAM(0);
    if (IN(1)) {
        pg8::SegOrder<3> S{}; S.G = G; S.c = bx; S.pa = (size_t)256 * D * 2; S.pb = (size_t)256 * D * 2;
        S.s[0] = pg8::Seg{XN0, Win_t, M / 256, INW / 256, 0};
        S.s[1] = pg8::Seg{HM, Wckv_t, BATCH * NMEM / 256, 2 * D / 256, 1};
        S.s[2] = pg8::Seg{Wckv_t + (size_t)D * D, HM, D / 256, BATCH, 2};
        pg8::gemm_phase<pg8::EpiP1, pg8::SegOrder<3>, true, true>(L, D, D, D, S, pg8::EpiP1{Qb, Kb, Vb, Ub, MK, MV, MVt, a.out});
    }
    SEAM(1);
    if (IN(2)) {
        for (int unit = bx; unit < BATCH * NKV * (SEQ / 64); unit += G) win_attn_unit(Qb, Kb, Vb, A2, a.attn_sinks, unit, L);
        { LAS float* pl = (LAS float*)L + wave * 256;
          for (int task = gw; task < DEC_B * DEC_T * NH; task += NGW) win_attn_sample(Qb, Kb, Vb, a.cache_win_k, a.cache_win_v, A2, a.attn_sinks, task, pl, lane); }
        pool_diff(Ub, a.state_pool, A2, gt, GT);
    }
    SEAM(2);
    if (IN(3)) {
        pg8::SegOrder<1> S{}; S.G = G; S.c = bx; S.pa = (size_t)256 * D * 2; S.pb = (size_t)256 * D * 2;
        S.s[0] = pg8::Seg{A2, Wo2_t, MP / 256, D / 256, 0};
        pg8::gemm_phase<pg8::EpiResidG, pg8::SegOrder<1>, true, true>(L, D, D, D, S, pg8::EpiResidG{a.x_prompt, a.x_sample - (size_t)MP * D, X, XB, rss1});
        gemm_mini(A2 + (size_t)MP * D, D, Wo2_t, D, MS, D, D, L, MiniResid{a.x_sample, X + (size_t)MP * D, XB + (size_t)MP * D, rss1 + (size_t)MP * 16});
    }
    SEAM(3);
    if (IN(4)) {
        pg8::SegOrder<1> S{}; S.G = G; S.c = bx; S.pa = (size_t)256 * D * 2; S.pb = (size_t)256 * D * 2;
        S.s[0] = pg8::Seg{XB, Wcq_t, MP / 256, D / 256, 0};
        pg8::gemm_phase<pg8::EpiRowScaleG<0>, pg8::SegOrder<1>, true, true>(L, D, D, D, S, pg8::EpiRowScaleG<0>{CQ, D, rss1, (1.0f / 16.0f) * LOG2E});
        gemm_mini(XB + (size_t)MP * D, D, Wcq_t, D, MS, D, D, L, MiniRowScale<0>{CQ + (size_t)MP * D, D, rss1 + (size_t)MP * 16, (1.0f / 16.0f) * LOG2E});
    }
    SEAM(4);
    if (IN(5)) {
        bf16_t* Pb = (bf16_t*)(ws + WS_P);
        const bool sample_first = ((bx >> 3) & 1) != 0;
        if (sample_first) for (int t0 = 2 * bx; t0 < DEC_B * NCH; t0 += 2 * G) cross_sample_pair(a.cache_mem_k, a.cache_mem_v, CQ, OC, t0, DEC_B * NCH, L);
        for (int Lu = bx; Lu < BATCH * NCH * (SEQ / 256); Lu += G) {
            const int xc = Lu & 7, idx = Lu >> 3, bh = xc * 2 + (idx >> 4), qp = idx & 15, b = bh >> 2, h = bh & 3;
            pg8::OneUnit S1; S1.u.pm = b * (SEQ / 256) + qp; S1.u.pn = h; S1.u.kind = 0;
            S1.u.a = (const char*)(CQ + ((size_t)(b * SEQ + qp * 256)) * D + h * CHD); S1.u.b = (const char*)(MK + (size_t)(b * NMEM) * D + h * CHD);
            pg8::gemm_phase<pg8::EpiSoftmaxP, pg8::OneUnit, false, true>(L, D, D, CHD, S1, pg8::EpiSoftmaxP{Pb});
            asm volatile("s_waitcnt vmcnt(0)" ::: "memory"); __syncthreads();
            pg8::OneUnit S2; S2.u.pm = S1.u.pm; S2.u.pn = h; S2.u.kind = 0;
            S2.u.a = (const char*)(Pb + ((size_t)(b * SEQ + qp * 256)) * D + h * CHD); S2.u.b = (const char*)(MVt + ((size_t)b * D + h * CHD) * NMEM);
            pg8::gemm_phase<pg8::EpiStoreBf16, pg8::OneUnit, true, true>(L, D, NMEM, NMEM, S2, pg8::EpiStoreBf16{OC});
            __syncthreads();
        }
        if (!sample_first) for (int t0 = 2 * bx; t0 < DEC_B * NCH; t0 += 2 * G) cross_sample_pair(a.cache_mem_k, a.cache_mem_v, CQ, OC, t0, DEC_B * NCH, L);
    }
    SEAM(5);
    if (IN(6)) {
        pg8::SegOrder<1> S{}; S.G = G; S.c = bx; S.pa = (size_t)256 * D * 2; S.pb = (size_t)256 * D * 2;
        S.s[0] = pg8::Seg{OC, Wco_t, MP / 256, D / 256, 0};
        pg8::gemm_phase<pg8::EpiResidG, pg8::SegOrder<1>, true, true>(L, D, D, D, S, pg8::EpiResidG{X, X, X, XB, rss2});
        gemm_mini(OC + (size_t)MP * D, D, Wco_t, D, MS, D, D, L, MiniResid{X + (size_t)MP * D, X + (size_t)MP * D, XB + (size_t)MP * D, rss2 + (size_t)MP * 16});
    }
    SEAM(6);
    if (IN(7)) {
        pg8::SegOrder<1> S{}; S.G = G; S.c = bx; S.pa = (size_t)256 * D * 2; S.pb = (size_t)256 * D * 2;
        S.s[0] = pg8::Seg{XB, Wup_t, MP / 256, DFF / 256, 0};
        pg8::gemm_phase<pg8::EpiRowScaleG<1>, pg8::SegOrder<1>, true, true>(L, D, D, D, S, pg8::EpiRowScaleG<1>{Hb, DFF, rss2, 1.0f});
        gemm_mini(XB + (size_t)MP * D, D, Wup_t, D, MS, DFF, D, L, MiniRowScale<1>{Hb + (size_t)MP * DFF, DFF, rss2 + (size_t)MP * 16, 1.0f});
    }
    SEAM(7);
    if (IN(8)) {
        pg8::SegOrder<1> S{}; S.G = G; S.c = bx; S.pa = (size_t)256 * DFF * 2; S.pb = (size_t)256 * DFF * 2;
        S.s[0] = pg8::Seg{Hb, Wdn_t, MP / 256, D / 256, 0};
        pg8::gemm_phase<pg8::EpiResidG, pg8::SegOrder<1>, true, true>(L, DFF, DFF, DFF, S, pg8::EpiResidG{X, X, X, nullptr, rss3});
        gemm_mini(Hb + (size_t)MP * DFF, DFF, Wdn_t, DFF, MS, D, DFF, L, MiniResid{X + (size_t)MP * D, X + (size_t)MP * D, nullptr, rss3 + (size_t)MP * 16});
    }
    SEAM(8);
    if (IN(9)) {
        for (int r = gw; r < M; r += NGW) {
            const float rs = rstd_from_slots(rss3, r);
            f32x4* xr = (f32x4*)(X + (size_t)r * D) + lane; const f32x4* gp = (const f32x4*)a.g_final + lane;
#pragma unroll
            for (int j = 0; j < 4; ++j) xr[64 * j] = xr[64 * j] * rs * gp[64 * j];
        }
    }
#undef IN
#undef SEAM
}

constexpr int N_PHASES = 10;
extern "C" void kernel_launch(void* const* d_in, const int* in_sizes, int n_in, void* d_out, int out_size, void* d_ws, size_t ws_size, hipStream_t stream) {
    static int grid = 0;
    if (grid == 0) {
        if (n_in != 24 || in_sizes[0] != MP * D || out_size != (int)O_END || ws_size < WS_END) {
            fprintf(stderr, "kernel_launch: unexpected shapes: n_in %d in0 %d out %d ws %zu (need %zu)\n", n_in, n_in > 0 ? in_sizes[0] : -1, out_size, ws_size, (size_t)WS_END); grid = -1; return; }
        int dev = 0, cus = 0, per_cu = 0;
        if (hipGetDevice(&dev) != hipSuccess || hipDeviceGetAttribute(&cus, hipDeviceAttributeMultiprocessorCount, dev) != hipSuccess) { grid = -1; return; }
        if (hipFuncSetAttribute((const void*)fwd, hipFuncAttributeMaxDynamicSharedMemorySize, LDS_BYTES) != hipSuccess) { fprintf(stderr, "kernel_launch: hipFuncSetAttribute failed\n"); grid = -1; return; }
        if (hipOccupancyMaxActiveBlocksPerMultiprocessor(&per_cu, (const void*)fwd, NTHREADS, LDS_BYTES) != hipSuccess || per_cu < 1) { fprintf(stderr, "kernel_launch: occupancy query says %d\n", per_cu); grid = -1; (void)hipGetLastError(); return; }
        grid = cus;
    }
    if (grid < 0) return;
    (void)hipMemsetAsync((char*)d_ws + WS_CTL, 0, CTL_ZERO_BYTES, stream);
    Args a{};
    const float** p = (const float**)&a;
    for (int i = 0; i < 24; ++i) p[i] = (const float*)d_in[i];
    a.out = (float*)d_out; a.ws = (unsigned char*)d_ws;
    if (MK_N_LAUNCHES == 1) { a.ph_lo = 0; a.ph_hi = N_PHASES; hipLaunchKernelGGL(fwd, dim3(grid), dim3(NTHREADS), LDS_BYTES, stream, a); }
    else for (int ph = 0; ph < N_PHASES; ++ph) { a.ph_lo = ph; a.ph_hi = ph + 1; hipLaunchKernelGGL(fwd, dim3(grid), dim3(NTHREADS), LDS_BYTES, stream, a); }
}
```

Measured before the change: 984.5 us.

## Use MFMA for sample window attention and GEMM-fold pooling weights into output projection

Rewrites the decode-sample sliding-window attention so one wave per (batch, kv-head) computes scores and P·V with 32x32x16 bf16 MFMA tiles, replacing the scalar per-head dot-product loop. The fused pooling/output weight, formerly built with a scalar triple loop, is now produced by a small bf16 GEMM over a block-diagonal pool matrix on 8 blocks during phase 1. It also batches loads in the weight transpose, processes two rows per wave in RMSNorm, removes dead naive GEMM code, and scopes thread-id computation per phase. The changes trade some bf16 rounding of cached K/V and of the fused weight for lower setup and attention cost, and run only one wave per block for sample attention.

```diff
diff --git a/kernel.hip b/kernel.hip
--- a/kernel.hip
+++ b/kernel.hip
@@ -40,7 +40,9 @@
 constexpr size_t WS_OC = 222 * MiB;
 constexpr size_t WS_P = 256 * MiB;
 constexpr size_t WS_H = 288 * MiB;
-constexpr size_t WS_END = 424 * MiB;
+constexpr size_t WS_WOB = 424 * MiB;
+constexpr size_t WS_BD = 425 * MiB;
+constexpr size_t WS_END = 426 * MiB;
 constexpr int CW_BAR = 4096;
 constexpr size_t WS_RSS = 1 * MiB;
 constexpr size_t RSS_BYTES = (size_t)M * 16 * 4;
@@ -140,119 +142,6 @@
     const float *g_mix, *w_in, *attn_sinks, *w_pool, *pool_scale, *w_out, *g_cross, *g_mem, *w_cq, *w_ck, *w_cv, *w_co, *g_ffn, *w_up, *w_down, *g_final;
     float* out; unsigned char* ws; int ph_lo, ph_hi;
 };
-
-template <class Epi>
-__device__ __forceinline__ void gemm_naive(const bf16_t* A, int lda, const bf16_t* Bt, int ldb, int Mr, int N, int K, const Epi& epi) {
-    const int wid = threadIdx.x >> 6, lane = threadIdx.x & 63, wr = wid >> 2, wc = wid & 3, fr = lane & 15, fq = lane >> 4;
-    const int tn_n = N / 256, ntiles = (Mr / 128) * tn_n;
-    for (int t = blockIdx.x; t < ntiles; t += gridDim.x) {
-        const int tm = t / tn_n, tn = t % tn_n;
-        const int r0 = tm * 128 + wr * 64, c0 = tn * 256 + wc * 64;
-        f32x4 acc[4][4];
-#pragma unroll
-        for (int i = 0; i < 4; ++i)
-#pragma unroll
-            for (int j = 0; j < 4; ++j) acc[i][j] = (f32x4){0.f, 0.f, 0.f, 0.f};
-        const bf16_t* ap = A + (size_t)(r0 + fr) * lda + fq * 8;
-        const bf16_t* bp = Bt + (size_t)(c0 + fr) * ldb + fq * 8;
-        for (int k0 = 0; k0 < K; k0 += 32) {
-            bf16x8 a[4], b[4];
-#pragma unroll
-            for (int i = 0; i < 4; ++i) a[i] = *(const bf16x8*)(ap + (size_t)(i * 16) * lda + k0);
-#pragma unroll
-            for (int j = 0; j < 4; ++j) b[j] = *(const bf16x8*)(bp + (size_t)(j * 16) * ldb + k0);
-#pragma unroll
-            for (int i = 0; i < 4; ++i)
-#pragma unroll
-                for (int j = 0; j < 4; ++j) acc[i][j] = __builtin_amdgcn_mfma_f32_16x16x32_bf16(b[j], a[i], acc[i][j], 0, 0, 0);
-        }
-        epi(acc, r0 + fr, c0 + 4 * fq, fq);
-    }
-}
-
-struct EpiProj {
-    bf16_t *Q, *Kb, *Vb, *U; float* out;
-    __device__ __forceinline__ void operator()(const f32x4 (&acc)[4][4], int row0, int col0, int) const {
-#pragma unroll
-        for (int i = 0; i < 4; ++i) {
-            const int row = row0 + 16 * i;
-            const bool samp = row >= MP;
-            int b, t; if (!samp) { b = row / SEQ; t = row % SEQ; } else { b = (row - MP) / DEC_T; t = (row - MP) % DEC_T; }
-#pragma unroll
-            for (int j = 0; j < 4; ++j) {
-                const int col = col0 + 16 * j; const f32x4 v = acc[i][j];
-                if (col < AW) {
-                    const float s = 0.125f * LOG2E;
-                    *(u32x2*)(Q + (size_t)row * AW + col) = (u32x2){pk2(v[0] * s, v[1] * s), pk2(v[2] * s, v[3] * s)};
-                } else if (col < AW + 2 * KVW) {
-                    const bool isv = col >= AW + KVW; const int c = col - AW - (isv ? KVW : 0);
-                    *(u32x2*)((isv ? Vb : Kb) + (size_t)row * KVW + c) = (u32x2){pk2(v[0], v[1]), pk2(v[2], v[3])};
-                    if (!samp) { if (t >= SEQ - WIN) *(f32x4*)(out + (isv ? O_WVP : O_WKP) + ((size_t)b * WIN + (t - (SEQ - WIN))) * KVW + c) = v; }
-                    else *(f32x4*)(out + (isv ? O_WVS : O_WKS) + ((size_t)b * WIN + (WIN - DEC_T + t)) * KVW + c) = v;
-                } else {
-                    const int c = col - AW - 2 * KVW;
-                    *(u32x2*)(U + (size_t)row * PW + c) = (u32x2){pk2(v[0], v[1]), pk2(v[2], v[3])};
-                    if (!samp) { if (t >= SEQ - PHIST) *(f32x4*)(out + O_PP + ((size_t)b * PHIST + (t - (SEQ - PHIST))) * PW + c) = v; }
-                    else *(f32x4*)(out + O_PS + ((size_t)b * PHIST + (PHIST - DEC_T + t)) * PW + c) = v;
-                }
-            }
-        }
-    }
-};
-struct EpiMemKV {
-    bf16_t *MK, *MV; float* out;
-    __device__ __forceinline__ void operator()(const f32x4 (&acc)[4][4], int row0, int col0, int) const {
-#pragma unroll
-        for (int i = 0; i < 4; ++i)
-#pragma unroll
-            for (int j = 0; j < 4; ++j) {
-                const int row = row0 + 16 * i, col = col0 + 16 * j; const f32x4 v = acc[i][j];
-                const bool isv = col >= D; const int c = col - (isv ? D : 0);
-                *(f32x4*)(out + (isv ? O_MVP : O_MKP) + (size_t)row * D + c) = v;
-                *(u32x2*)((isv ? MV : MK) + (size_t)row * D + c) = (u32x2){pk2(v[0], v[1]), pk2(v[2], v[3])};
-            }
-    }
-};
-struct EpiResid {
-    const float* base; float* X; bf16_t* XB; float* rss;
-    __device__ __forceinline__ void operator()(const f32x4 (&acc)[4][4], int row0, int col0, int fq) const {
-#pragma unroll
-        for (int i = 0; i < 4; ++i) {
-            const int row = row0 + 16 * i; float s = 0.f;
-#pragma unroll
-            for (int j = 0; j < 4; ++j) {
-                const int col = col0 + 16 * j;
-                const f32x4 v = *(const f32x4*)(base + (size_t)row * D + col) + acc[i][j];
-                *(f32x4*)(X + (size_t)row * D + col) = v;
-                if (XB) *(u32x2*)(XB + (size_t)row * D + col) = (u32x2){pk2(v[0], v[1]), pk2(v[2], v[3])};
-                s += (v[0] * v[0] + v[1] * v[1]) + (v[2] * v[2] + v[3] * v[3]);
-            }
-            s += __shfl_xor(s, 16); s += __shfl_xor(s, 32);
-            if (fq == 0) atomicAdd(rss + row, s);
-        }
-    }
-};
-template <int ACT>
-struct EpiRowScale {
-    bf16_t* O; int ldo; const float* rss; float scale;
-    __device__ __forceinline__ void operator()(const f32x4 (&acc)[4][4], int row0, int col0, int) const {
-#pragma unroll
-        for (int i = 0; i < 4; ++i) {
-            const int row = row0 + 16 * i; const float rs = rsqrtf(rss[row] * (1.0f / D) + EPS);
-#pragma unroll
-            for (int j = 0; j < 4; ++j) {
-                const int col = col0 + 16 * j; f32x4 v = acc[i][j] * rs;
-                if (ACT == 1) {
-#pragma unroll
-                    for (int e = 0; e < 4; ++e) { const float r = fmaxf(v[e], 0.f); v[e] = r * r; }
-                }
-                v = v * scale;
-                *(u32x2*)(O + (size_t)row * ldo + col) = (u32x2){pk2(v[0], v[1]), pk2(v[2], v[3])};
-            }
-        }
-    }
-};
-
 
 namespace pg8 {
 constexpr int BM = 256, BK = 64, HALF = 128, HTB = HALF * BK * 2, STAGE_BYTES = 8 * HTB, NXCD = 8, WGM = 8;
@@ -639,13 +528,13 @@
     }
 };
 
-__device__ __forceinline__ void conv_weight(const float* W, const float* g, int K, int N, bf16_t* Wt, size_t gt, size_t GT) {
-    for (size_t i = gt; i < (size_t)K * N; i += GT) { const int k = (int)(i / N), n = (int)(i % N); Wt[(size_t)n * K + k] = (bf16_t)f2bf(W[i] * (g ? g[k] : 1.f)); }
-}
 __device__ __forceinline__ void p0_transpose_item(const float* __restrict__ W, const float* __restrict__ g, int N, bf16_t* WT, int ldk, LAS float* scr, int item, int lane) {
     const int nblk = N / 32, kb = item / nblk, nb = item % nblk, k0 = 64 * kb, n0 = 32 * nb;
-#pragma unroll 8
-    for (int i = 0; i < 32; ++i) { const int kk = 2 * i + (lane >> 5); scr[kk * 33 + (lane & 31)] = W[(size_t)(k0 + kk) * N + n0 + (lane & 31)] * (g ? g[k0 + kk] : 1.0f); }
+    float wv[32];
+#pragma unroll
+    for (int i = 0; i < 32; ++i) wv[i] = W[(size_t)(k0 + 2 * i + (lane >> 5)) * N + n0 + (lane & 31)];
+#pragma unroll
+    for (int i = 0; i < 32; ++i) { const int kk = 2 * i + (lane >> 5); scr[kk * 33 + (lane & 31)] = wv[i] * (g ? g[k0 + kk] : 1.0f); }
     asm volatile("s_waitcnt lgkmcnt(0)" ::: "memory");
     const int c = lane & 7;
 #pragma unroll
@@ -654,15 +543,18 @@
         *(u32x4*)(WT + (size_t)(n0 + n) * ldk + k0 + 8 * c) = o; }
     asm volatile("s_waitcnt lgkmcnt(0)" ::: "memory");
 }
-__device__ __forceinline__ void norm_rows(const float* X, bf16_t* O, int rows, int gw, int NGW, int lane) {
-    for (int r = gw; r < rows; r += NGW) {
-        const f32x4* xr = (const f32x4*)(X + (size_t)r * D) + lane; f32x4 v[4]; float s = 0.f;
-#pragma unroll
-        for (int j = 0; j < 4; ++j) { v[j] = xr[64 * j]; s += (v[j][0] * v[j][0] + v[j][1] * v[j][1]) + (v[j][2] * v[j][2] + v[j][3] * v[j][3]); }
-        const float rs = rsqrtf(wave_sum(s) * (1.f / D) + EPS);
-        u32x2* o = (u32x2*)(O + (size_t)r * D) + lane;
-#pragma unroll
-        for (int j = 0; j < 4; ++j) o[64 * j] = (u32x2){pk2(v[j][0] * rs, v[j][1] * rs), pk2(v[j][2] * rs, v[j][3] * rs)};
+__device__ __forceinline__ void norm_rows(const float* __restrict__ X, bf16_t* O, int rows, int gw, int NGW, int lane) {
+    for (int r = gw; r < rows; r += 2 * NGW) {
+        const int r2 = r + NGW < rows ? r + NGW : r;
+        const f32x4* xa = (const f32x4*)(X + (size_t)r * D) + lane; const f32x4* xb = (const f32x4*)(X + (size_t)r2 * D) + lane; f32x4 va[4], vb[4]; float sa = 0.f, sb = 0.f;
+#pragma unroll
+        for (int j = 0; j < 4; ++j) { va[j] = xa[64 * j]; vb[j] = xb[64 * j]; }
+#pragma unroll
+        for (int j = 0; j < 4; ++j) { sa += (va[j][0] * va[j][0] + va[j][1] * va[j][1]) + (va[j][2] * va[j][2] + va[j][3] * va[j][3]); sb += (vb[j][0] * vb[j][0] + vb[j][1] * vb[j][1]) + (vb[j][2] * vb[j][2] + vb[j][3] * vb[j][3]); }
+        const float ra = rsqrtf(wave_sum(sa) * (1.f / D) + EPS), rb = rsqrtf(wave_sum(sb) * (1.f / D) + EPS);
+        u32x2* oa = (u32x2*)(O + (size_t)r * D) + lane; u32x2* ob = (u32x2*)(O + (size_t)r2 * D) + lane;
+#pragma unroll
+        for (int j = 0; j < 4; ++j) { oa[64 * j] = (u32x2){pk2(va[j][0] * ra, va[j][1] * ra), pk2(va[j][2] * ra, va[j][3] * ra)}; ob[64 * j] = (u32x2){pk2(vb[j][0] * rb, vb[j][1] * rb), pk2(vb[j][2] * rb, vb[j][3] * rb)}; }
     }
 }
 
@@ -831,45 +723,85 @@
     __syncthreads();
 }
 __device__ __forceinline__ void win_attn_sample(const bf16_t* __restrict__ Qb, const bf16_t* __restrict__ Kb, const bf16_t* __restrict__ Vb, const float* __restrict__ ck, const float* __restrict__ cv,
-                                                bf16_t* A2, const float* __restrict__ sinks, int task, LAS float* pl, int lane) {
-    const int h = task & 7, t = (task >> 3) & 7, b = task >> 6, kvh = h >> 2, row = MP + b * DEC_T + t;
-    float q[HD];
-    { const u32x4* qp = (const u32x4*)(Qb + (size_t)row * AW + h * HD);
-#pragma unroll
-      for (int c = 0; c < 8; ++c) { const u32x4 w = qp[c];
-#pragma unroll
-          for (int e = 0; e < 4; ++e) { q[c * 8 + 2 * e] = __builtin_bit_cast(float, w[e] << 16); q[c * 8 + 2 * e + 1] = __builtin_bit_cast(float, w[e] & 0xffff0000u); } } }
+                                                bf16_t* A2, const float* __restrict__ sinks, int task, LAS unsigned char* wl, int lane_in) {
+    int lane = lane_in; asm volatile("" : "+v"(lane));
+    const int b = task >> 1, kvh = task & 1, r32 = lane & 31, hi = lane >> 5, g = r32 >> 3, t = r32 & 7, h = kvh * 4 + g;
+    const size_t row = (size_t)MP + b * DEC_T + t;
+    bf16x8 qr[4];
+#pragma unroll
+    for (int d0 = 0; d0 < 4; ++d0) qr[d0] = *(const bf16x8*)(Qb + row * AW + h * HD + d0 * 16 + hi * 8);
+    f32x16 p[5];
+#pragma unroll
+    for (int tile = 0; tile < 5; ++tile) {
+        f32x16 acc = {};
+        if (tile < 4) {
+            const float* kp = ck + ((size_t)b * WIN + tile * 32 + r32) * KVW + kvh * HD + hi * 8;
+            f32x4 kv[8];
+#pragma unroll
+            for (int d0 = 0; d0 < 4; ++d0) { kv[2 * d0] = *(const f32x4*)(kp + d0 * 16); kv[2 * d0 + 1] = *(const f32x4*)(kp + d0 * 16 + 4); }
+#pragma unroll
+            for (int d0 = 0; d0 < 4; ++d0) acc = __builtin_amdgcn_mfma_f32_32x32x16_bf16(__builtin_bit_cast(bf16x8, pg8::pack8(kv[2 * d0], kv[2 * d0 + 1])), qr[d0], acc, 0, 0, 0);
+        } else {
+            const int rr = r32 < DEC_T ? r32 : DEC_T - 1;
+            const bf16_t* kp = Kb + ((size_t)MP + b * DEC_T + rr) * KVW + kvh * HD + hi * 8;
+#pragma unroll
+            for (int d0 = 0; d0 < 4; ++d0) acc = __builtin_amdgcn_mfma_f32_32x32x16_bf16(*(const bf16x8*)(kp + d0 * 16), qr[d0], acc, 0, 0, 0);
+        }
+        p[tile] = acc;
+    }
     const float slope = __builtin_amdgcn_exp2f(-(float)(h + 1)) * LOG2E, sink = sinks[h] * LOG2E;
-    float sv[3]; float mx = sink;
-#pragma unroll
-    for (int k = 0; k < 3; ++k) {
-        const int i = lane + 64 * k; float s = -3.0e38f;
-        if (i <= WIN) {
-            float acc = 0.f;
-            if (i > t) { const f32x4* kp = (const f32x4*)(ck + ((size_t)b * WIN + (WIN + t - i)) * KVW + kvh * HD);
-#pragma unroll
-                for (int c = 0; c < 16; ++c) { const f32x4 w = kp[c]; acc += q[4 * c] * w[0] + q[4 * c + 1] * w[1] + q[4 * c + 2] * w[2] + q[4 * c + 3] * w[3]; } }
-            else { const u32x4* kp = (const u32x4*)(Kb + (size_t)(row - i) * KVW + kvh * HD);
-#pragma unroll
-                for (int c = 0; c < 8; ++c) { const u32x4 w = kp[c];
-#pragma unroll
-                    for (int e = 0; e < 4; ++e) acc += q[c * 8 + 2 * e] * __builtin_bit_cast(float, w[e] << 16) + q[c * 8 + 2 * e + 1] * __builtin_bit_cast(float, w[e] & 0xffff0000u); } }
-            s = acc - slope * (float)i;
-        }
-        sv[k] = s; mx = fmaxf(mx, s);
-    }
-    mx = wave_max(mx);
+    float mx = sink;
+#pragma unroll
+    for (int tile = 0; tile < 5; ++tile)
+#pragma unroll
+        for (int r = 0; r < 16; ++r) {
+            const int dist = 128 + t - (32 * tile + crow(r, hi));
+            const float s = (dist >= 0 && dist <= WIN) ? p[tile][r] - slope * (float)dist : -3.0e38f;
+            p[tile][r] = s; mx = fmaxf(mx, s);
+        }
+    mx = fmaxf(mx, __shfl_xor(mx, 32));
     float l = 0.f;
 #pragma unroll
-    for (int k = 0; k < 3; ++k) { const int i = lane + 64 * k; const float e = (i <= WIN) ? __builtin_amdgcn_exp2f(sv[k] - mx) : 0.f; l += e; if (i <= WIN) pl[i] = e; }
-    l = wave_sum(l) + __builtin_amdgcn_exp2f(sink - mx);
+    for (int tile = 0; tile < 5; ++tile)
+#pragma unroll
+        for (int r = 0; r < 16; ++r) { const float e = __builtin_amdgcn_exp2f(p[tile][r] - mx); p[tile][r] = e; l += e; }
+    l += __shfl_xor(l, 32); l += __builtin_amdgcn_exp2f(sink - mx);
+    LAS float* wsf = (LAS float*)wl;
+    if (hi == 0) wsf[r32] = l;
+    f32x16 o[2] = {{}, {}};
+#pragma unroll
+    for (int ks = 0; ks < 9; ++ks) {
+        const f32x16& ps = p[ks >> 1]; const int r0 = 8 * (ks & 1);
+        u32x4 pw; pw.x = pg8::cvt_pk_bf16(ps[r0], ps[r0 + 1]); pw.y = pg8::cvt_pk_bf16(ps[r0 + 2], ps[r0 + 3]); pw.z = pg8::cvt_pk_bf16(ps[r0 + 4], ps[r0 + 5]); pw.w = pg8::cvt_pk_bf16(ps[r0 + 6], ps[r0 + 7]);
+        const bf16x8 pa = __builtin_bit_cast(bf16x8, pw);
+#pragma unroll
+        for (int d0 = 0; d0 < 2; ++d0) {
+            bf16x8 vf;
+            if (ks < 8) {
+                const float* vp = cv + ((size_t)b * WIN + 16 * ks + 4 * hi) * KVW + kvh * HD + d0 * 32 + r32;
+                float f[8];
+#pragma unroll
+                for (int j = 0; j < 8; ++j) f[j] = vp[(size_t)(8 * (j >> 2) + (j & 3)) * KVW];
+                u32x4 w; w.x = pg8::cvt_pk_bf16(f[0], f[1]); w.y = pg8::cvt_pk_bf16(f[2], f[3]); w.z = pg8::cvt_pk_bf16(f[4], f[5]); w.w = pg8::cvt_pk_bf16(f[6], f[7]);
+                vf = __builtin_bit_cast(bf16x8, w);
+            } else {
+#pragma unroll
+                for (int j = 0; j < 8; ++j) { int nr = 8 * (j >> 2) + 4 * hi + (j & 3); nr = nr < DEC_T ? nr : DEC_T - 1; vf[j] = (short)Vb[((size_t)MP + b * DEC_T + nr) * KVW + kvh * HD + d0 * 32 + r32]; }
+            }
+            o[d0] = __builtin_amdgcn_mfma_f32_32x32x16_bf16(pa, vf, o[d0], 0, 0, 0);
+        }
+    }
     asm volatile("s_waitcnt lgkmcnt(0)" ::: "memory");
-    float o = 0.f;
-    for (int i = 0; i <= t; ++i) o += pl[i] * bf2f(Vb[(size_t)(row - i) * KVW + kvh * HD + lane]);
-    const float* vc = cv + ((size_t)b * WIN) * KVW + kvh * HD + lane;
-#pragma unroll 8
-    for (int j = t; j < WIN; ++j) o += pl[WIN + t - j] * vc[(size_t)j * KVW];
-    A2[(size_t)row * D + h * HD + lane] = (bf16_t)f2bf(o / l);
+    LAS bf16_t* stg = (LAS bf16_t*)(wl + 256);
+#pragma unroll
+    for (int r = 0; r < 16; ++r) {
+        const int orow = crow(r, hi); const float il = 1.0f / wsf[orow];
+        stg[orow * 64 + r32] = (bf16_t)f2bf(o[0][r] * il); stg[orow * 64 + 32 + r32] = (bf16_t)f2bf(o[1][r] * il);
+    }
+    asm volatile("s_waitcnt lgkmcnt(0)" ::: "memory");
+#pragma unroll
+    for (int i = 0; i < 4; ++i) { const int q = i * 8 + (lane >> 3), ch = lane & 7;
+        *(u32x4*)(A2 + ((size_t)MP + b * DEC_T + (q & 7)) * D + (kvh * 4 + (q >> 3)) * HD + ch * 8) = *(const LAS u32x4*)(stg + q * 64 + ch * 8); }
     asm volatile("s_waitcnt lgkmcnt(0)" ::: "memory");
 }
 __device__ __forceinline__ void pool_diff(const bf16_t* __restrict__ Ub, const float* __restrict__ sp, bf16_t* A2, size_t gt, size_t GT) {
@@ -894,10 +826,9 @@
 
 __global__ void __launch_bounds__(NTHREADS, 2) fwd(Args a) {
     extern __shared__ __attribute__((aligned(16))) unsigned char lds[];
-    const int tid = threadIdx.x, lane = tid & 63, wave = tid >> 6;
     const int G = gridDim.x, bx = blockIdx.x;
-    const size_t gt = (size_t)bx * NTHREADS + tid, GT = (size_t)G * NTHREADS;
-    const int gw = bx * NWAVES + wave, NGW = G * NWAVES;
+    const size_t GT = (size_t)G * NTHREADS; const int NGW = G * NWAVES;
+#define LOCAL_IDS int tid_o = threadIdx.x; asm volatile("" : "+v"(tid_o)); const int tid = tid_o, lane = tid & 63, wave = tid >> 6; const size_t gt = (size_t)bx * NTHREADS + tid; const int gw = bx * NWAVES + wave; (void)lane; (void)gt; (void)gw;
     unsigned char* ws = a.ws;
     unsigned* ctl = (unsigned*)(ws + WS_CTL);
     float* rss1 = (float*)(ws + WS_RSS); float* rss2 = (float*)(ws + WS_RSS + RSS_BYTES); float* rss3 = (float*)(ws + WS_RSS + 2 * RSS_BYTES);
@@ -905,12 +836,13 @@
     bf16_t* Wcq_t = (bf16_t*)(ws + WS_WCQ); bf16_t* Wco_t = (bf16_t*)(ws + WS_WCO); bf16_t* Wup_t = (bf16_t*)(ws + WS_WUP); bf16_t* Wdn_t = (bf16_t*)(ws + WS_WDN);
     bf16_t* HM = (bf16_t*)(ws + WS_HM); bf16_t* MK = (bf16_t*)(ws + WS_MK); bf16_t* MV = (bf16_t*)(ws + WS_MV); bf16_t* MVt = (bf16_t*)(ws + WS_MVT);
     LAS unsigned char* L = (LAS unsigned char*)lds;
+    bf16_t* WoB_t = (bf16_t*)(ws + WS_WOB); bf16_t* BDm = (bf16_t*)(ws + WS_BD);
     bf16_t* XN0 = (bf16_t*)(ws + WS_XN0); bf16_t* Qb = (bf16_t*)(ws + WS_Q); bf16_t* Kb = (bf16_t*)(ws + WS_K); bf16_t* Vb = (bf16_t*)(ws + WS_V); bf16_t* Ub = (bf16_t*)(ws + WS_U);
     bf16_t* A2 = (bf16_t*)(ws + WS_A2); bf16_t* XB = (bf16_t*)(ws + WS_XB); bf16_t* CQ = (bf16_t*)(ws + WS_CQ); bf16_t* OC = (bf16_t*)(ws + WS_OC); bf16_t* Hb = (bf16_t*)(ws + WS_H);
     float* X = a.out;
 
     volatile LAS unsigned* MISC = (volatile LAS unsigned*)((LAS unsigned char*)lds + (LDS_BYTES - 256));
-    if (tid < 32) MISC[tid] = 0u;
+    if (threadIdx.x < 32) MISC[threadIdx.x] = 0u;
     __syncthreads();
     XcdBarrier bar; bar.bar = ctl + CW_BAR; bar.x = 0; bar.st = nullptr;
     if (MK_N_LAUNCHES == 1) bar = xcd_barrier_post(ctl + CW_BAR, MISC + 8);
@@ -926,10 +858,11 @@
 #define SEAM(k) do { if (IN(k) && IN((k) + 1)) xcd_barrier(bar); } while (0)
 
     if (IN(0)) {
+        LOCAL_IDS
         {
             LAS float* scr = (LAS float*)(L + wave * 16384);
             constexpr int I_IN = (D / 64) * (INW / 32), I_SQ = (D / 64) * (D / 32), I_O = (AW / 64) * (D / 32), I_UP = (D / 64) * (DFF / 32), I_DN = (DFF / 64) * (D / 32);
-            constexpr int NITEMS = I_IN + 4 * I_SQ + I_O + I_UP + I_DN;
+            constexpr int NITEMS = I_IN + 4 * I_SQ + 2 * I_O + I_UP + I_DN;
             for (int it = gw; it < NITEMS; it += NGW) {
                 int r = it;
                 if (r < I_UP) { p0_transpose_item(a.w_up, a.g_ffn, DFF, Wup_t, D, scr, r, lane); continue; } r -= I_UP;
@@ -939,13 +872,17 @@
                 if (r < I_SQ) { p0_transpose_item(a.w_cv, a.g_mem, D, Wckv_t + (size_t)D * D, D, scr, r, lane); continue; } r -= I_SQ;
                 if (r < I_SQ) { p0_transpose_item(a.w_cq, a.g_cross, D, Wcq_t, D, scr, r, lane); continue; } r -= I_SQ;
                 if (r < I_SQ) { p0_transpose_item(a.w_co, nullptr, D, Wco_t, D, scr, r, lane); continue; } r -= I_SQ;
-                p0_transpose_item(a.w_out, nullptr, D, Wo2_t, D, scr, r, lane);
-            }
-        }
-        for (size_t i = gt; i < (size_t)PW * D; i += GT) {
-            const int cc = (int)(i / D), n = (int)(i % D), g = cc / 128, c = cc % 128; float s = 0.f;
-            for (int e = 0; e < 128; ++e) s += a.w_pool[((size_t)g * 128 + c) * 128 + e] * a.pool_scale[g * 128 + e] * a.w_out[(size_t)(AW + g * 128 + e) * D + n];
-            Wo2_t[(size_t)n * D + AW + cc] = (bf16_t)f2bf(s);
+                if (r < I_O) { p0_transpose_item(a.w_out, nullptr, D, Wo2_t, D, scr, r, lane); continue; } r -= I_O;
+                p0_transpose_item(a.w_out + (size_t)AW * D, nullptr, D, WoB_t, PW, scr, r, lane);
+            }
+        }
+        for (size_t i = gt; i < (size_t)PW * PW / 8; i += GT) {
+            const int cc = (int)(i / (PW / 8)), e0 = (int)(i % (PW / 8)) * 8, g = cc / 128;
+            u32x4 w = (u32x4){0u, 0u, 0u, 0u};
+            if (e0 / 128 == g) { const float* wp = a.w_pool + (size_t)cc * 128 + (e0 & 127); const float* sc = a.pool_scale + e0;
+                const f32x4 w0 = *(const f32x4*)wp * *(const f32x4*)sc, w1 = *(const f32x4*)(wp + 4) * *(const f32x4*)(sc + 4);
+                w = (u32x4){pk2(w0[0], w0[1]), pk2(w0[2], w0[3]), pk2(w1[0], w1[1]), pk2(w1[2], w1[3])}; }
+            *(u32x4*)(BDm + (size_t)cc * PW + e0) = w;
         }
         norm_rows(a.x_prompt, XN0, MP, gw, NGW, lane);
         norm_rows(a.x_sample, XN0 + (size_t)MP * D, MS, gw, NGW, lane);
@@ -967,12 +904,17 @@
         S.s[1] = pg8::Seg{HM, Wckv_t, BATCH * NMEM / 256, 2 * D / 256, 1};
         S.s[2] = pg8::Seg{Wckv_t + (size_t)D * D, HM, D / 256, BATCH, 2};
         pg8::gemm_phase<pg8::EpiP1, pg8::SegOrder<3>, true, true>(L, D, D, D, S, pg8::EpiP1{Qb, Kb, Vb, Ub, MK, MV, MVt, a.out});
+        if (bx >= G - 8) {
+            pg8::SegOrder<1> S2{}; S2.G = 8; S2.c = bx - (G - 8); S2.pa = (size_t)256 * PW * 2; S2.pb = (size_t)256 * PW * 2;
+            S2.s[0] = pg8::Seg{WoB_t, BDm, D / 256, PW / 256, 0};
+            pg8::gemm_phase<pg8::EpiStoreBf16, pg8::SegOrder<1>, true, true>(L, PW, PW, PW, S2, pg8::EpiStoreBf16{Wo2_t + AW});
+        }
     }
     SEAM(1);
     if (IN(2)) {
+        LOCAL_IDS
         for (int unit = bx; unit < BATCH * NKV * (SEQ / 64); unit += G) win_attn_unit(Qb, Kb, Vb, A2, a.attn_sinks, unit, L);
-        { LAS float* pl = (LAS float*)L + wave * 256;
-          for (int task = gw; task < DEC_B * DEC_T * NH; task += NGW) win_attn_sample(Qb, Kb, Vb, a.cache_win_k, a.cache_win_v, A2, a.attn_sinks, task, pl, lane); }
+        if (wave == 0) for (int task = bx; task < DEC_B * NKV; task += G) win_attn_sample(Qb, Kb, Vb, a.cache_win_k, a.cache_win_v, A2, a.attn_sinks, task, L, lane);
         pool_diff(Ub, a.state_pool, A2, gt, GT);
     }
     SEAM(2);
@@ -1030,6 +972,7 @@
     }
     SEAM(8);
     if (IN(9)) {
+        LOCAL_IDS
         for (int r = gw; r < M; r += NGW) {
             const float rs = rstd_from_slots(rss3, r);
             f32x4* xr = (f32x4*)(X + (size_t)r * D) + lane; const f32x4* gp = (const f32x4*)a.g_final + lane;
```

New measurement: 879.1 us. 10.7% less time.
